# Kernel tuning notes

Hardware: AMD Instinct MI355X
Metric: run time of the kernel (lower is better)

The kernel has to match this reference:

```python
"""Hybrid bidirectional encoder trunk: DEPTH layers of a Hymba-style parallel-head-group block.

Per layer (pre-RMSNorm everywhere, plain residual adds):
  x = x + 1/2 * SwiGLU_1(RMSNorm(x))                       (macaron first half-step FFN)
  h = RMSNorm(x); [q|k|v|u] = h @ W_in                    (one combined input projection)
  a = windowed GQA(q,k,v) over |i-j|<=128 with per-head sink logit and shared T5 relative bias
  s = GLU(GELU(S5_fwd(u) + S5_bwd(u) + D*u))               (bidirectional complex-diagonal MIMO SSM)
  x = x + concat(RMSNorm(a), RMSNorm(s)) @ W_out          (one output projection)
  x = x + 1/2 * SwiGLU_2(RMSNorm(x))                       (macaron second half-step FFN)
Final RMSNorm.
Input x: (BATCH, SEQ, D_MODEL) float32. Output: (BATCH, SEQ, D_MODEL).
"""
import math
import jax, jax.numpy as jnp
from jax import lax

D_MODEL = 1024
BATCH = 8
SEQ = 4096
DEPTH = 4

D_MIX = D_MODEL
N_HEADS = 8
N_KV_HEADS = 2
HEAD_DIM = 64
D_ATTN = N_HEADS * HEAD_DIM
D_KV = N_KV_HEADS * HEAD_DIM
D_SSM = D_MIX - D_ATTN
SSM_GROUP = 16
N_SSM_GROUPS = D_SSM // SSM_GROUP
SSM_STATE = 64
N_DIR = 2
WINDOW = 128
BLOCK = 128
N_BUCKETS = 32
MAX_DISTANCE = 128
D_FF = 2816
D_IN = D_ATTN + 2 * D_KV + D_SSM
EPS = 1e-6
NEG_INF = -1e30


def rms_norm(x, g):
    xf = x.astype(jnp.float32)
    y = xf * lax.rsqrt(jnp.mean(xf * xf, axis=-1, keepdims=True) + EPS)
    return (y * g.astype(jnp.float32)).astype(x.dtype)


def swiglu(x, w_gate, w_up, w_down):
    return (jax.nn.silu(x @ w_gate) * (x @ w_up)) @ w_down


def t5_bucket(rel):
    """Bidirectional T5 bucket of rel = key_pos - query_pos (int32 array)."""
    half = N_BUCKETS // 2
    max_exact = half // 2
    ret = jnp.where(rel > 0, half, 0)
    n = jnp.abs(rel)
    nf = jnp.maximum(n, 1).astype(jnp.float32)
    large = max_exact + (jnp.log(nf / max_exact) / math.log(MAX_DISTANCE / max_exact)
                         * (half - max_exact)).astype(jnp.int32)
    large = jnp.minimum(large, half - 1)
    return ret + jnp.where(n < max_exact, n, large)


def banded_attention(q, k, v, sink, bias):
    """q: (B,L,H,Dh); k,v: (B,L,KV,Dh); sink: (H,); bias: (H,BLOCK,3*BLOCK). Returns (B,L,D_ATTN)."""
    b, l = q.shape[0], q.shape[1]
    nb = l // BLOCK
    grp = N_HEADS // N_KV_HEADS
    qb = q.reshape(b, nb, BLOCK, N_KV_HEADS, grp, HEAD_DIM)

    def windows(t):
        tb = t.reshape(b, nb, BLOCK, N_KV_HEADS, HEAD_DIM)
        pad = jnp.pad(tb, ((0, 0), (1, 1), (0, 0), (0, 0), (0, 0)))
        return jnp.concatenate([pad[:, :-2], pad[:, 1:-1], pad[:, 2:]], axis=2)

    kw, vw = windows(k), windows(v)
    s = jnp.einsum('bnqkgd,bnskd->bnkgqs', qb, kw).astype(jnp.float32) * (HEAD_DIM ** -0.5)
    s = s + bias.astype(jnp.float32).reshape(N_KV_HEADS, grp, BLOCK, 3 * BLOCK)
    qpos = jnp.arange(BLOCK)[:, None]
    kpos = jnp.arange(3 * BLOCK)[None, :] - BLOCK
    in_band = jnp.abs(kpos - qpos) <= WINDOW
    kabs = jnp.arange(nb)[:, None] * BLOCK + kpos
    k_valid = (kabs >= 0) & (kabs < l)
    mask = in_band[None] & k_valid[:, None, :]
    s = jnp.where(mask[None, :, None, None], s, NEG_INF)
    sink_b = sink.astype(jnp.float32).reshape(N_KV_HEADS, grp, 1, 1)
    m = jnp.maximum(jnp.max(s, axis=-1, keepdims=True), sink_b)
    p = jnp.exp(s - m)
    denom = jnp.sum(p, axis=-1, keepdims=True) + jnp.exp(sink_b - m)
    p = (p / denom).astype(v.dtype)
    o = jnp.einsum('bnkgqs,bnskd->bnqkgd', p, vw)
    return o.reshape(b, l, D_ATTN)


def _scan_combine(e1, e2):
    a1r, a1i, b1r, b1i = e1
    a2r, a2i, b2r, b2i = e2
    return (a2r * a1r - a2i * a1i,
            a2r * a1i + a2i * a1r,
            a2r * b1r - a2i * b1i + b2r,
            a2r * b1i + a2i * b1r + b2i)


def s5_direction(u, a_re, a_im, log_dt, b_re, b_im, c_re, c_im, reverse):
    """u: (B,L,G,H) f32; a: (G,P); log_dt: (G,); b: (G,P,H); c: (G,H,P). Returns Re(C state): (B,L,G,H)."""
    dt = jnp.exp(log_dt)[:, None]
    mag = jnp.exp(dt * a_re)
    ab_re = mag * jnp.cos(dt * a_im)
    ab_im = mag * jnp.sin(dt * a_im)
    den = a_re * a_re + a_im * a_im
    nr, ni = ab_re - 1.0, ab_im
    k_re = (nr * a_re + ni * a_im) / den
    k_im = (ni * a_re - nr * a_im) / den
    bb_re = k_re[..., None] * b_re - k_im[..., None] * b_im
    bb_im = k_re[..., None] * b_im + k_im[..., None] * b_re
    x_re = jnp.einsum('blgh,gph->blgp', u, bb_re)
    x_im = jnp.einsum('blgh,gph->blgp', u, bb_im)
    shape = x_re.shape
    elems = (jnp.broadcast_to(ab_re, shape), jnp.broadcast_to(ab_im, shape), x_re, x_im)
    _, _, s_re, s_im = lax.associative_scan(_scan_combine, elems, reverse=reverse, axis=1)
    return jnp.einsum('blgp,ghp->blgh', s_re, c_re) - jnp.einsum('blgp,ghp->blgh', s_im, c_im)


def s5_mixer(u, a_re, a_im, log_dt, b_re, b_im, c_re, c_im, d, w_glu, b_glu):
    """u: (B,L,D_SSM). Direction-stacked params have leading dim 2 (fwd, bwd). Returns (B,L,D_SSM)."""
    bsz, l = u.shape[0], u.shape[1]
    f32 = jnp.float32
    uf = u.astype(f32)
    ug = uf.reshape(bsz, l, N_SSM_GROUPS, SSM_GROUP)
    y = jnp.zeros_like(ug)
    for di, rev in ((0, False), (1, True)):
        y = y + s5_direction(ug, a_re[di].astype(f32), a_im[di].astype(f32), log_dt[di].astype(f32),
                             b_re[di].astype(f32), b_im[di].astype(f32),
                             c_re[di].astype(f32), c_im[di].astype(f32), rev)
    y = y.reshape(bsz, l, D_SSM) + d.astype(f32) * uf
    z = jax.nn.gelu(y)
    out = z * jax.nn.sigmoid(z @ w_glu.astype(f32) + b_glu.astype(f32))
    return out.astype(u.dtype)


def setup_inputs(seed: int = 0) -> dict:
    key = jax.random.key(seed)
    ks = iter(jax.random.split(key, 40))
    f32 = jnp.float32

    def nrm(shape, scale):
        return jax.random.normal(next(ks), shape, f32) * scale

    def gain(shape):
        return 1.0 + 0.02 * jax.random.normal(next(ks), shape, f32)

    L, D, G, P, H = DEPTH, D_MODEL, N_SSM_GROUPS, SSM_STATE, SSM_GROUP
    a_re_init = -0.5 * jnp.ones((L, N_DIR, G, P), f32)
    a_im_init = jnp.broadcast_to(jnp.pi * jnp.arange(P, dtype=f32), (L, N_DIR, G, P))
    return {
        "x": nrm((BATCH, SEQ, D), 1.0),
        "rel_bias_table": nrm((N_BUCKETS, N_HEADS), 0.5),
        "ffn1_norm": gain((L, D)),
        "ffn1_w_gate": nrm((L, D, D_FF), D ** -0.5),
        "ffn1_w_up": nrm((L, D, D_FF), D ** -0.5),
        "ffn1_w_down": nrm((L, D_FF, D), D_FF ** -0.5),
        "mix_norm": gain((L, D)),
        "w_in": nrm((L, D, D_IN), D ** -0.5),
        "attn_sink": nrm((L, N_HEADS), 0.5),
        "ssm_a_re": a_re_init - 0.02 * jnp.abs(jax.random.normal(next(ks), (L, N_DIR, G, P), f32)),
        "ssm_a_im": a_im_init + 0.01 * jax.random.normal(next(ks), (L, N_DIR, G, P), f32),
        "ssm_log_dt": jax.random.uniform(next(ks), (L, N_DIR, G), f32, math.log(1e-3), math.log(1e-1)),
        "ssm_b_re": nrm((L, N_DIR, G, P, H), (2.0 * H) ** -0.5),
        "ssm_b_im": nrm((L, N_DIR, G, P, H), (2.0 * H) ** -0.5),
        "ssm_c_re": nrm((L, N_DIR, G, H, P), (2.0 * P) ** -0.5),
        "ssm_c_im": nrm((L, N_DIR, G, H, P), (2.0 * P) ** -0.5),
        "ssm_d": nrm((L, D_SSM), 1.0),
        "ssm_w_glu": nrm((L, D_SSM, D_SSM), D_SSM ** -0.5),
        "ssm_b_glu": nrm((L, D_SSM), 0.01),
        "attn_out_norm": gain((L, D_ATTN)),
        "ssm_out_norm": gain((L, D_SSM)),
        "w_out": nrm((L, D_MIX, D), D_MIX ** -0.5),
        "ffn2_norm": gain((L, D)),
        "ffn2_w_gate": nrm((L, D, D_FF), D ** -0.5),
        "ffn2_w_up": nrm((L, D, D_FF), D ** -0.5),
        "ffn2_w_down": nrm((L, D_FF, D), D_FF ** -0.5),
        "final_norm": gain((D,)),
    }


def reference(x, rel_bias_table, ffn1_norm, ffn1_w_gate, ffn1_w_up, ffn1_w_down, mix_norm, w_in,
              attn_sink, ssm_a_re, ssm_a_im, ssm_log_dt, ssm_b_re, ssm_b_im, ssm_c_re, ssm_c_im,
              ssm_d, ssm_w_glu, ssm_b_glu, attn_out_norm, ssm_out_norm, w_out, ffn2_norm,
              ffn2_w_gate, ffn2_w_up, ffn2_w_down, final_norm):
    bsz, l = x.shape[0], x.shape[1]
    rel = (jnp.arange(3 * BLOCK)[None, :] - BLOCK) - jnp.arange(BLOCK)[:, None]
    bias = jnp.transpose(rel_bias_table[t5_bucket(rel)], (2, 0, 1))
    split_pts = [D_ATTN, D_ATTN + D_KV, D_ATTN + 2 * D_KV]
    for i in range(DEPTH):
        x = x + 0.5 * swiglu(rms_norm(x, ffn1_norm[i]), ffn1_w_gate[i], ffn1_w_up[i], ffn1_w_down[i])
        h = rms_norm(x, mix_norm[i])
        proj = h @ w_in[i]
        q, k, v, u = jnp.split(proj, split_pts, axis=-1)
        attn = banded_attention(q.reshape(bsz, l, N_HEADS, HEAD_DIM),
                                k.reshape(bsz, l, N_KV_HEADS, HEAD_DIM),
                                v.reshape(bsz, l, N_KV_HEADS, HEAD_DIM),
                                attn_sink[i], bias)
        ssm = s5_mixer(u, ssm_a_re[i], ssm_a_im[i], ssm_log_dt[i], ssm_b_re[i], ssm_b_im[i],
                       ssm_c_re[i], ssm_c_im[i], ssm_d[i], ssm_w_glu[i], ssm_b_glu[i])
        mixed = jnp.concatenate([rms_norm(attn, attn_out_norm[i]), rms_norm(ssm, ssm_out_norm[i])], axis=-1)
        x = x + mixed @ w_out[i]
        x = x + 0.5 * swiglu(rms_norm(x, ffn2_norm[i]), ffn2_w_gate[i], ffn2_w_up[i], ffn2_w_down[i])
    return rms_norm(x, final_norm)
```

## Files before the change

kernel.hip:

```cpp
#include <hip/hip_runtime.h>
#include <hip/hip_cooperative_groups.h>
#include <cstdio>
#include <cstdint>
namespace cg = cooperative_groups;
namespace pg8 {
#define PG8_LAS __attribute__((address_space(3)))
typedef unsigned short bf16_t;
typedef short bf16x8 __attribute__((ext_vector_type(8)));
typedef float f32x4 __attribute__((ext_vector_type(4)));
typedef unsigned u32x4 __attribute__((ext_vector_type(4)));
constexpr int BM = 256, BK = 64, HALF = 128, HTB = HALF * BK * 2  , STAGE_BYTES = 8 * HTB, NXCD = 8, WGM = 8;

__host__ __device__ __forceinline__ int lds_byte(int r, int c) { const int st = (r >> 4) * 2 + (c >> 5), rr = r & 15, cc = c & 31, ob = rr * 64 + cc * 2; return st * 1024 + (ob ^ (((ob >> 9) & 1) << 5)); }
__host__ __device__ __forceinline__ void stage_rc(int b, int& R, int& C) { const int st = b / 1024, sb = b % 1024, swz = sb ^ (((sb >> 9) & 1) << 5); R = (st >> 1) * 16 + swz / 64; C = (st & 1) * 32 + (swz % 64) / 2; }
__host__ __device__ __forceinline__ int perm32(int rho) { const int n = rho >> 4, i = rho & 15; return 8 * (i >> 2) + 4 * n + (i & 3); }

struct Unit { int pm, pn; };
struct Gemm { const bf16_t* A; const bf16_t* Bt; int M, N, K; };

struct StaticOrder {
    int nM, nN, nwg, G, c;
    __host__ __device__ void init(int M, int N, int G_, int c_) { nM = M / BM; nN = N / BM; nwg = nM * nN; G = G_; c = c_; }
    __host__ __device__ bool next(int i, Unit& u) const {
        const long L = (long)i * G + c; if (L >= nwg) return false;
        int wgid = (int)L; { const int q = nwg / NXCD, r = nwg % NXCD, xcd = wgid % NXCD, off = wgid / NXCD; wgid = (xcd < r ? xcd * (q + 1) : r * (q + 1) + (xcd - r) * q) + off; }
        const int nig = WGM * nN, gid = wgid / nig, fm = gid * WGM, gsz = (nM - fm) < WGM ? (nM - fm) : WGM;
        u.pm = fm + ((wgid % nig) % gsz); u.pn = (wgid % nig) / gsz; return true;
    }
    __device__ __forceinline__ void a_ready(const Unit&) const {}
    __device__ __forceinline__ void done(const Unit&) const {}
};

typedef float f32x2 __attribute__((ext_vector_type(2)));
typedef __bf16 bf16x2_t __attribute__((ext_vector_type(2)));
__device__ __forceinline__ unsigned cvt_pk_bf16(float lo, float hi) { const f32x2 v = {lo, hi}; return __builtin_bit_cast(unsigned, __builtin_convertvector(v, bf16x2_t)); }
typedef unsigned u32x2 __attribute__((ext_vector_type(2)));
constexpr float RMS_EPS = 1e-6f;
__device__ __forceinline__ float bf_lo(unsigned w) { return __uint_as_float(w << 16); }
__device__ __forceinline__ float bf_hi(unsigned w) { return __uint_as_float(w & 0xffff0000u); }
__device__ __forceinline__ float fast_sigmoid(float v) { return __builtin_amdgcn_rcpf(1.0f + __builtin_amdgcn_exp2f(-1.4426950408889634f * v)); }
__device__ __forceinline__ float row_rstd16(const float* ssq, int row, int fq) {
    const f32x4 v = *(const f32x4*)(ssq + ((size_t)fq * 32768 + row) * 4);
    float s = (v[0] + v[1]) + (v[2] + v[3]);
    s += __shfl_xor(s, 16); s += __shfl_xor(s, 32);
    return __builtin_amdgcn_rsqf(s * (1.0f / 1024.0f) + RMS_EPS);
}
__device__ __forceinline__ float row_rstd8(const float* ssq2, int row, int fq) {
    const f32x2 v = *(const f32x2*)(ssq2 + ((size_t)(fq & 1) * 32768 + row) * 4 + 2 * (fq >> 1));
    float s = v[0] + v[1];
    s += __shfl_xor(s, 16); s += __shfl_xor(s, 32);
    return __builtin_amdgcn_rsqf(s * (1.0f / 512.0f) + RMS_EPS);
}

struct EpiSwiGLU {
    static constexpr bool PERM = true, AFTER_DRAIN = false;
    bf16_t* H; const float* ssq;
    __device__ __forceinline__ void operator()(const f32x4 (&acc)[2][2][4][2], const Unit& u, int wr, int wc, int fr, int fq) const {
        const int row0 = u.pm * BM + wr * 64 + fr, hc = u.pn * 128 + wc * 32 + 8 * fq;
#pragma unroll
        for (int ai = 0; ai < 2; ++ai)
#pragma unroll
            for (int m = 0; m < 4; ++m) {
                const int row = row0 + ai * HALF + m * 16;
                const float rs = row_rstd16(ssq, row, fq);
                float o[8];
#pragma unroll
                for (int n = 0; n < 2; ++n)
#pragma unroll
                    for (int j = 0; j < 4; ++j) { const float g = acc[ai][0][m][n][j] * rs, up = acc[ai][1][m][n][j] * rs; o[4 * n + j] = g * fast_sigmoid(g) * up; }
                u32x4 w; w.x = cvt_pk_bf16(o[0], o[1]); w.y = cvt_pk_bf16(o[2], o[3]); w.z = cvt_pk_bf16(o[4], o[5]); w.w = cvt_pk_bf16(o[6], o[7]);
                *(u32x4*)(H + (size_t)row * 2816 + hc) = w;
            }
    }
};

template <bool ROWSCALE, bool FINAL> struct EpiResid {
    static constexpr bool PERM = false, AFTER_DRAIN = false;
    float* x; bf16_t* xb; float* ssq; const float* ssq2; float scale;
    __device__ __forceinline__ void operator()(const f32x4 (&acc)[2][2][4][2], const Unit& u, int wr, int wc, int fr, int fq) const {
        const int row0 = u.pm * BM + wr * 64 + fr, col0 = u.pn * BM + wc * 32 + 4 * fq;
#pragma unroll
        for (int ai = 0; ai < 2; ++ai)
#pragma unroll
            for (int m = 0; m < 4; ++m) {
                const int row = row0 + ai * HALF + m * 16;
                float sc = scale; if (ROWSCALE) sc = row_rstd8(ssq2, row, fq);
                float ss = 0.f;
#pragma unroll
                for (int bj = 0; bj < 2; ++bj)
#pragma unroll
                    for (int n = 0; n < 2; ++n) {
                        const size_t off = (size_t)row * 1024 + col0 + bj * HALF + n * 16;
                        const f32x4 xv = *(const f32x4*)(x + off);
                        const f32x4 o = xv + acc[ai][bj][m][n] * sc;
                        *(f32x4*)(x + off) = o;
                        if (FINAL) { u32x2 w; w.x = cvt_pk_bf16(o[0], o[1]); w.y = cvt_pk_bf16(o[2], o[3]); *(u32x2*)(xb + off) = w;
                            ss += (o[0] * o[0] + o[1] * o[1]) + (o[2] * o[2] + o[3] * o[3]); }
                    }
                if (FINAL) { ss += __shfl_xor(ss, 16); ss += __shfl_xor(ss, 32); if (fq == 0) ssq[((size_t)u.pn * 32768 + row) * 4 + wc] = ss; }
            }
    }
};

struct EpiProj {
    static constexpr bool PERM = true, AFTER_DRAIN = false;
    bf16_t* proj; bf16_t* vT; const float* ssq;
    __device__ __forceinline__ void operator()(const f32x4 (&acc)[2][2][4][2], const Unit& u, int wr, int wc, int fr, int fq) const {
        const int row0 = u.pm * BM + wr * 64 + fr;
#pragma unroll
        for (int ai = 0; ai < 2; ++ai)
#pragma unroll
            for (int m = 0; m < 4; ++m) {
                const int row = row0 + ai * HALF + m * 16;
                const float rs = row_rstd16(ssq, row, fq);
#pragma unroll
                for (int bj = 0; bj < 2; ++bj) {
                    const f32x4 v0 = acc[ai][bj][m][0] * rs, v1 = acc[ai][bj][m][1] * rs;
                    u32x4 w; w.x = cvt_pk_bf16(v0[0], v0[1]); w.y = cvt_pk_bf16(v0[2], v0[3]); w.z = cvt_pk_bf16(v1[0], v1[1]); w.w = cvt_pk_bf16(v1[2], v1[3]);
                    if (u.pn == 2 && bj == 1) {
                        const int vc = wc * 32 + 8 * fq, b = row >> 12, t = row & 4095;
                        bf16_t* dst = vT + ((size_t)(b * 2 + (vc >> 6)) * 64 + (vc & 63)) * 4096 + t;
                        dst[0 * 4096] = (bf16_t)(w.x & 0xffffu); dst[1 * 4096] = (bf16_t)(w.x >> 16);
                        dst[2 * 4096] = (bf16_t)(w.y & 0xffffu); dst[3 * 4096] = (bf16_t)(w.y >> 16);
                        dst[4 * 4096] = (bf16_t)(w.z & 0xffffu); dst[5 * 4096] = (bf16_t)(w.z >> 16);
                        dst[6 * 4096] = (bf16_t)(w.w & 0xffffu); dst[7 * 4096] = (bf16_t)(w.w >> 16);
                    } else {
                        *(u32x4*)(proj + (size_t)row * 1280 + u.pn * BM + bj * HALF + wc * 32 + 8 * fq) = w;
                    }
                }
            }
    }
};

struct EpiGlu {
    static constexpr bool PERM = true, AFTER_DRAIN = false;
    const bf16_t* z; bf16_t* s; const float* bglu; float* ssq2;
    __device__ __forceinline__ void operator()(const f32x4 (&acc)[2][2][4][2], const Unit& u, int wr, int wc, int fr, int fq) const {
        const int row0 = u.pm * BM + wr * 64 + fr;
#pragma unroll
        for (int ai = 0; ai < 2; ++ai)
#pragma unroll
            for (int m = 0; m < 4; ++m) {
                const int row = row0 + ai * HALF + m * 16;
                float ss = 0.f;
#pragma unroll
                for (int bj = 0; bj < 2; ++bj) {
                    const int c0 = u.pn * BM + bj * HALF + wc * 32 + 8 * fq;
                    const u32x4 zw = *(const u32x4*)(z + (size_t)row * 512 + c0);
                    const f32x4 b0 = *(const f32x4*)(bglu + c0), b1 = *(const f32x4*)(bglu + c0 + 4);
                    const f32x4 a0 = acc[ai][bj][m][0] + b0, a1 = acc[ai][bj][m][1] + b1;
                    float o[8];
                    o[0] = bf_lo(zw.x) * fast_sigmoid(a0[0]); o[1] = bf_hi(zw.x) * fast_sigmoid(a0[1]);
                    o[2] = bf_lo(zw.y) * fast_sigmoid(a0[2]); o[3] = bf_hi(zw.y) * fast_sigmoid(a0[3]);
                    o[4] = bf_lo(zw.z) * fast_sigmoid(a1[0]); o[5] = bf_hi(zw.z) * fast_sigmoid(a1[1]);
                    o[6] = bf_lo(zw.w) * fast_sigmoid(a1[2]); o[7] = bf_hi(zw.w) * fast_sigmoid(a1[3]);
#pragma unroll
                    for (int j = 0; j < 8; ++j) ss += o[j] * o[j];
                    u32x4 w; w.x = cvt_pk_bf16(o[0], o[1]); w.y = cvt_pk_bf16(o[2], o[3]); w.z = cvt_pk_bf16(o[4], o[5]); w.w = cvt_pk_bf16(o[6], o[7]);
                    *(u32x4*)(s + (size_t)row * 512 + c0) = w;
                }
                ss += __shfl_xor(ss, 16); ss += __shfl_xor(ss, 32); if (fq == 0) ssq2[((size_t)u.pn * 32768 + row) * 4 + wc] = ss;
            }
    }
};
template <class Epi, class Sched, bool ALIGN_EPI = false, bool SP2 = false>
__device__ __forceinline__ void gemm_phase(PG8_LAS unsigned char* lds, const Gemm g, const Sched& S, const Epi& E) {
    int tid_ = threadIdx.x; asm volatile("" : "+v"(tid_));
    const int tid = tid_, wid = __builtin_amdgcn_readfirstlane(tid >> 6), lane = tid & 63, wr = wid >> 2, wc = wid & 3, fr = lane & 15, fq = lane >> 4;
    const int K = g.K, nt = K / BK;
    unsigned voffA[2], voffB[2];
#pragma unroll
    for (int i = 0; i < 2; ++i) { int R, C; stage_rc(tid * 16 + i * 8192, R, C); const int Rb = Epi::PERM ? ((R & ~31) + perm32(R & 31)) : R;
        voffA[i] = (unsigned)(R * K + C) * 2u; voffB[i] = (unsigned)(Rb * K + C) * 2u; }
    const size_t kstep = (size_t)(BK * 2);
    const size_t hstep = (size_t)HALF * K * 2;
    const size_t tstep = 2 * hstep;
    const unsigned ldsw = (unsigned)wid * 1024u;
    const int aoff = lds_byte(wr * 64 + fr, fq * 8), boff = lds_byte(wc * 32 + fr, fq * 8);
#define PG8_SA(b, h) (((b) * 2 + (h)) * HTB)
#define PG8_SB(b, h) ((4 + (b) * 2 + (h)) * HTB)
#define PG8_STAGE(bufoff, gbase, voff) do { _Pragma("unroll") for (int _i = 0; _i < 2; ++_i) \
        __builtin_amdgcn_global_load_lds((const unsigned*)((const char*)(gbase) + (voff)[_i]), (PG8_LAS unsigned*)(lds + (bufoff) + ldsw + _i * 8192), 16, 0, 0); } while (0)
#define PG8_LDA(dst, b, h) do { _Pragma("unroll") for (int m = 0; m < 4; ++m) _Pragma("unroll") for (int k = 0; k < 2; ++k) dst[m][k] = *(const PG8_LAS bf16x8*)(lds + PG8_SA(b, h) + aoff + m * 2048 + k * 1024); } while (0)
#define PG8_LDB(dst, b, h) do { _Pragma("unroll") for (int n = 0; n < 2; ++n) _Pragma("unroll") for (int k = 0; k < 2; ++k) dst[n][k] = *(const PG8_LAS bf16x8*)(lds + PG8_SB(b, h) + boff + n * 2048 + k * 1024); } while (0)
#define PG8_MMA(ai, bj, At, Bt) do { __builtin_amdgcn_s_setprio(1); _Pragma("unroll") for (int m = 0; m < 4; ++m) _Pragma("unroll") for (int n = 0; n < 2; ++n) _Pragma("unroll") for (int k = 0; k < 2; ++k) \
        acc[ai][bj][m][n] = __builtin_amdgcn_mfma_f32_16x16x32_bf16(Bt[n][k], At[m][k], acc[ai][bj][m][n], 0, 0, 0); __builtin_amdgcn_s_setprio(0); } while (0)
#define PG8_WAIT_V(n) asm volatile("s_waitcnt vmcnt(" #n ")" ::: "memory")
#define PG8_WAIT_L(n) asm volatile("s_waitcnt lgkmcnt(" #n ")" ::: "memory")
#define PG8_BAR __builtin_amdgcn_s_barrier()
#define PG8_SCHED __builtin_amdgcn_sched_barrier(0)
    Unit cur, nxt; int ui = 0;
    if (!S.next(0, cur)) return;
    f32x4 acc[2][2][4][2];
#pragma unroll
    for (int a = 0; a < 2; ++a)
#pragma unroll
        for (int b = 0; b < 2; ++b)
#pragma unroll
            for (int m = 0; m < 4; ++m)
#pragma unroll
                for (int n = 0; n < 2; ++n) acc[a][b][m][n] = (f32x4){0.f, 0.f, 0.f, 0.f};
    bf16x8 At[4][2], B0[2][2], B1[2][2];
    const char* cA = (const char*)g.A + (size_t)cur.pm * tstep; const char* cB = (const char*)g.Bt + (size_t)cur.pn * tstep;
    S.a_ready(cur);
    if constexpr (SP2) {
        PG8_STAGE(PG8_SB(0, 0), cB, voffB); PG8_STAGE(PG8_SB(0, 1), cB + hstep, voffB); PG8_STAGE(PG8_SA(0, 0), cA, voffA); PG8_STAGE(PG8_SA(0, 1), cA + hstep, voffA);
        if (wr == 1) PG8_BAR;
        PG8_WAIT_V(2); PG8_BAR;
        PG8_STAGE(PG8_SB(1, 0), cB + kstep, voffB); PG8_STAGE(PG8_SA(1, 0), cA + kstep, voffA); PG8_STAGE(PG8_SB(1, 1), cB + hstep + kstep, voffB);
        PG8_WAIT_V(6); PG8_BAR;
    } else {
        PG8_STAGE(PG8_SB(0, 0), cB, voffB); PG8_STAGE(PG8_SA(0, 0), cA, voffA); PG8_STAGE(PG8_SB(0, 1), cB + hstep, voffB); PG8_STAGE(PG8_SA(0, 1), cA + hstep, voffA);
        if (wr == 1) PG8_BAR;
        PG8_WAIT_V(4); PG8_BAR;
        PG8_STAGE(PG8_SB(1, 0), cB + kstep, voffB); PG8_STAGE(PG8_SA(1, 0), cA + kstep, voffA); PG8_STAGE(PG8_SB(1, 1), cB + hstep + kstep, voffB);
        PG8_WAIT_V(6); PG8_BAR;
    }
    for (;;) {
        const bool has_next = S.next(ui + 1, nxt);
        const char* nA = has_next ? (const char*)g.A + (size_t)nxt.pm * tstep : cA; const char* nB = has_next ? (const char*)g.Bt + (size_t)nxt.pn * tstep : cB;
        for (int t = 0; t < nt; t += 2) {
            const bool last = (t == nt - 2);
            const char* a1 = cA + (size_t)(t + 1) * kstep;
            const char* a2 = last ? nA : cA + (size_t)(t + 2) * kstep; const char* b2 = last ? nB : cB + (size_t)(t + 2) * kstep;
            const char* a3 = a2 + kstep; const char* b3 = b2 + kstep;
            if (last && has_next) S.a_ready(nxt);
            if constexpr (SP2) {
            PG8_LDB(B0, 0, 0); PG8_LDB(B1, 0, 1); PG8_SCHED; PG8_LDA(At, 0, 0); PG8_STAGE(PG8_SA(1, 1), a1 + hstep, voffA);
            PG8_WAIT_V(8); PG8_WAIT_L(0); PG8_BAR; PG8_MMA(0, 0, At, B0); PG8_MMA(0, 1, At, B1); PG8_BAR; PG8_SCHED;
            PG8_LDA(At, 0, 1); PG8_STAGE(PG8_SB(0, 0), b2, voffB); PG8_STAGE(PG8_SB(0, 1), b2 + hstep, voffB); PG8_STAGE(PG8_SA(0, 0), a2, voffA);
            PG8_WAIT_V(8); PG8_WAIT_L(0); PG8_BAR; PG8_MMA(1, 0, At, B0); PG8_MMA(1, 1, At, B1); PG8_BAR; PG8_SCHED;
            PG8_LDB(B0, 1, 0); PG8_LDB(B1, 1, 1); PG8_SCHED; PG8_LDA(At, 1, 0); PG8_STAGE(PG8_SA(0, 1), a2 + hstep, voffA);
            PG8_WAIT_V(8); PG8_WAIT_L(0); PG8_BAR; PG8_MMA(0, 0, At, B0); PG8_MMA(0, 1, At, B1); PG8_BAR; PG8_SCHED;
            PG8_LDA(At, 1, 1); PG8_STAGE(PG8_SB(1, 0), b3, voffB); PG8_STAGE(PG8_SB(1, 1), b3 + hstep, voffB); PG8_STAGE(PG8_SA(1, 0), a3, voffA);
            PG8_WAIT_V(8); PG8_WAIT_L(0); PG8_BAR; PG8_MMA(1, 0, At, B0); PG8_MMA(1, 1, At, B1); PG8_BAR; PG8_SCHED;
            } else {
            PG8_LDB(B0, 0, 0); PG8_SCHED; PG8_LDA(At, 0, 0); PG8_STAGE(PG8_SA(1, 1), a1 + hstep, voffA);
            PG8_WAIT_L(8); PG8_BAR; PG8_WAIT_L(0); PG8_MMA(0, 0, At, B0); PG8_BAR; PG8_SCHED;
            PG8_LDB(B1, 0, 1); PG8_STAGE(PG8_SB(0, 0), b2, voffB);
            PG8_BAR; PG8_WAIT_L(0); PG8_MMA(0, 1, At, B1); PG8_BAR;
            PG8_LDA(At, 0, 1); PG8_STAGE(PG8_SA(0, 0), a2, voffA);
            PG8_BAR; PG8_WAIT_L(0); PG8_MMA(1, 0, At, B0); PG8_BAR; PG8_SCHED;
            PG8_STAGE(PG8_SB(0, 1), b2 + hstep, voffB);
            PG8_WAIT_V(6); PG8_BAR; PG8_MMA(1, 1, At, B1); PG8_BAR;
            PG8_LDB(B0, 1, 0); PG8_SCHED; PG8_LDA(At, 1, 0); PG8_STAGE(PG8_SA(0, 1), a2 + hstep, voffA);
            PG8_WAIT_L(8); PG8_BAR; PG8_WAIT_L(0); PG8_MMA(0, 0, At, B0); PG8_BAR; PG8_SCHED;
            PG8_LDB(B1, 1, 1); PG8_STAGE(PG8_SB(1, 0), b3, voffB);
            PG8_BAR; PG8_WAIT_L(0); PG8_MMA(0, 1, At, B1); PG8_BAR;
            PG8_LDA(At, 1, 1); PG8_STAGE(PG8_SA(1, 0), a3, voffA);
            PG8_BAR; PG8_WAIT_L(0); PG8_MMA(1, 0, At, B0); PG8_BAR; PG8_SCHED;
            PG8_STAGE(PG8_SB(1, 1), b3 + hstep, voffB);
            PG8_WAIT_V(6); PG8_BAR; PG8_MMA(1, 1, At, B1); PG8_BAR;
            }
        }
        if constexpr (ALIGN_EPI) { if (wr == 0) PG8_BAR; }
        if constexpr (!Epi::AFTER_DRAIN) { E(acc, cur, wr, wc, fr, fq); S.done(cur); }
        if (!has_next) break;
#pragma unroll
        for (int a = 0; a < 2; ++a)
#pragma unroll
            for (int b = 0; b < 2; ++b)
#pragma unroll
                for (int m = 0; m < 4; ++m)
#pragma unroll
                    for (int n = 0; n < 2; ++n) acc[a][b][m][n] = (f32x4){0.f, 0.f, 0.f, 0.f};
        cur = nxt; cA = nA; cB = nB; ++ui;
        if constexpr (ALIGN_EPI) { if (wr == 1) PG8_BAR; }
    }
    PG8_WAIT_V(0);
    if constexpr (!ALIGN_EPI) { if (wr == 0) PG8_BAR; }
    PG8_BAR;
    if constexpr (Epi::AFTER_DRAIN) { E.fused(acc, cur, wr, wc, fr, fq, lds, wid, lane); S.done(cur); }
#undef PG8_SA
#undef PG8_SB
#undef PG8_STAGE
#undef PG8_LDA
#undef PG8_LDB
#undef PG8_MMA
#undef PG8_WAIT_V
#undef PG8_WAIT_L
#undef PG8_BAR
#undef PG8_SCHED
}
}

#ifndef DIAG_NOCARRY
#define DIAG_NOCARRY 0
#endif
#ifndef DUP_MIX
#define DUP_MIX 0
#endif
#ifndef DUP_G1
#define DUP_G1 0
#endif
#ifndef DIAG_MIXER
#define DIAG_MIXER 1
#endif
#define LAS __attribute__((address_space(3)))
typedef unsigned short bf16;
typedef short bf16x8 __attribute__((ext_vector_type(8)));
typedef short s16x4 __attribute__((ext_vector_type(4)));
typedef float f32x2 __attribute__((ext_vector_type(2)));
typedef float f32x4 __attribute__((ext_vector_type(4)));
typedef float f32x16 __attribute__((ext_vector_type(16)));
typedef unsigned u32x2 __attribute__((ext_vector_type(2)));
typedef unsigned u32x4 __attribute__((ext_vector_type(4)));

constexpr int NT = 32768, SEQ = 4096, DM = 1024, DFF = 2816, DIN = 1280, NLAYER = 4;
constexpr float LOG2E = 1.4426950408889634f;
constexpr int NWAVES = 8, NTHREADS = 512;
constexpr int LDS_BYTES = 147456;
constexpr size_t MiB = 1u << 20;
constexpr size_t W_GU1 = 0, W_D1 = W_GU1 + (size_t)5632 * 1024 * 2, W_IN = W_D1 + (size_t)1024 * 2816 * 2, W_GLU = W_IN + (size_t)1280 * 1024 * 2,
                 W_OA = W_GLU + (size_t)512 * 512 * 2, W_OS = W_OA + (size_t)1024 * 512 * 2, W_GU2 = W_OS + (size_t)1024 * 512 * 2,
                 W_D2 = W_GU2 + (size_t)5632 * 1024 * 2, W_LAYER = W_D2 + (size_t)1024 * 2816 * 2;
static_assert(W_LAYER == 38 * MiB, "weights per layer");
constexpr size_t WS_W = 0, WS_XB = 152 * MiB, WS_BIG = 216 * MiB, WS_H = WS_BIG, WS_PROJ = WS_BIG, WS_AN = WS_BIG + 80 * MiB, WS_Z = WS_BIG + 112 * MiB, WS_S = WS_BIG + 144 * MiB,
                 WS_VT = 392 * MiB, WS_YSCR = 400 * MiB, WS_SEGE = 464 * MiB, WS_SSQ = 466 * MiB, WS_SSQ2 = 468 * MiB, WS_ABAR = 469 * MiB, WS_APOW = WS_ABAR + 256 * 1024,
                 WS_BB = 470 * MiB, WS_CC = 471 * MiB, WS_CTL = 472 * MiB, CTL_BYTES = 16384, WS_END = 473 * MiB;

struct Args { const float* in[27]; float* out; unsigned char* ws; };

__device__ __forceinline__ unsigned f2bf(float f) { unsigned u = __builtin_bit_cast(unsigned, f); return (u + 0x7fffu + ((u >> 16) & 1u)) >> 16; }
typedef __bf16 bf16x2_t __attribute__((ext_vector_type(2)));
__device__ __forceinline__ unsigned pk2(float lo, float hi) { const f32x2 v = {lo, hi}; return __builtin_bit_cast(unsigned, __builtin_convertvector(v, bf16x2_t)); }
__device__ __forceinline__ float bflo(unsigned w) { return __uint_as_float(w << 16); }
__device__ __forceinline__ float bfhi(unsigned w) { return __uint_as_float(w & 0xffff0000u); }
__device__ __forceinline__ float bf2f(bf16 v) { return __uint_as_float((unsigned)v << 16); }
#define LDS_FENCE() asm volatile("s_waitcnt lgkmcnt(0)" ::: "memory")
__device__ __forceinline__ float wave_sum(float v) {
#pragma unroll
    for (int o = 1; o < 64; o <<= 1) v += __shfl_xor(v, o);
    return v;
}
__device__ __forceinline__ int crow(int r, int hi) { return (r & 3) + 8 * (r >> 2) + 4 * hi; }

__device__ __forceinline__ void tr_item(const float* W, int ldw, int K, bf16* WT, int k0, int n0, int drow0, const float* gain, float cs, LAS float* scr, int lane) {
#pragma unroll 8
    for (int i = 0; i < 32; ++i) { const int kk = 2 * i + (lane >> 5); float v = W[(size_t)(k0 + kk) * ldw + n0 + (lane & 31)] * cs; if (gain) v *= gain[k0 + kk]; scr[kk * 33 + (lane & 31)] = v; }
    LDS_FENCE();
    const int c = lane & 7;
#pragma unroll
    for (int j = 0; j < 4; ++j) { const int n = (lane >> 3) + 8 * j; const LAS float* s = scr + (8 * c) * 33 + n;
        u32x4 o; o.x = pk2(s[0 * 33], s[1 * 33]); o.y = pk2(s[2 * 33], s[3 * 33]); o.z = pk2(s[4 * 33], s[5 * 33]); o.w = pk2(s[6 * 33], s[7 * 33]);
        *(u32x4*)(WT + (size_t)(drow0 + n) * K + k0 + 8 * c) = o; }
    LDS_FENCE();
}
__device__ __forceinline__ void sincos_rr(float th, float& s, float& c) {
    const float k = rintf(th * 0.6366197723675814f);
    float r = fmaf(-k, 1.5707963705062866f, th); r = fmaf(-k, -4.371138828673793e-8f, r);
    const float r2 = r * r;
    const float sp = r + r * r2 * (-1.6666667e-1f + r2 * (8.3333333e-3f + r2 * (-1.9841270e-4f + r2 * 2.7557319e-6f)));
    const float cp = 1.0f + r2 * (-0.5f + r2 * (4.1666667e-2f + r2 * (-1.3888889e-3f + r2 * 2.4801587e-5f)));
    const int q = ((int)k) & 3;
    s = (q == 0) ? sp : (q == 1) ? cp : (q == 2) ? -sp : -cp;
    c = (q == 0) ? cp : (q == 1) ? -sp : (q == 2) ? -cp : sp;
}
__device__ __forceinline__ void prologue(const Args& a, LAS unsigned char* lds, int G) {
    int tid_ = threadIdx.x; asm volatile("" : "+v"(tid_));
    const int tid = tid_, lane = tid & 63, wave = __builtin_amdgcn_readfirstlane(tid >> 6);
    LAS float* scr = (LAS float*)(lds + wave * 16384);
    const int gw = blockIdx.x * NWAVES + wave, NGW = G * NWAVES;
    constexpr int I_GU = 16 * 88, I_D = 44 * 32, I_IN = 16 * 40, I_GLU = 8 * 16, I_O = 8 * 32;
    constexpr int C1 = I_GU, C2 = C1 + I_GU, C3 = C2 + I_D, C4 = C3 + I_IN, C5 = C4 + I_GLU, C6 = C5 + I_O, C7 = C6 + I_O, C8 = C7 + I_GU, C9 = C8 + I_GU, C10 = C9 + I_D;
    for (int it = gw; it < NLAYER * C10; it += NGW) {
        const int l = it / C10; int r = it % C10;
        unsigned char* wl = a.ws + WS_W + (size_t)l * W_LAYER;
        const float* W; int ldw, K, nblk; bf16* WT; const float* gain = nullptr; int mode = 0;
        if (r < C1)       { W = a.in[3] + (size_t)l * 1024 * 2816; ldw = 2816; K = 1024; nblk = 88; WT = (bf16*)(wl + W_GU1); gain = a.in[2] + l * 1024; mode = 1; }
        else if (r < C2)  { r -= C1; W = a.in[4] + (size_t)l * 1024 * 2816; ldw = 2816; K = 1024; nblk = 88; WT = (bf16*)(wl + W_GU1); gain = a.in[2] + l * 1024; mode = 2; }
        else if (r < C3)  { r -= C2; W = a.in[5] + (size_t)l * 2816 * 1024; ldw = 1024; K = 2816; nblk = 32; WT = (bf16*)(wl + W_D1); }
        else if (r < C4)  { r -= C3; W = a.in[7] + (size_t)l * 1024 * 1280; ldw = 1280; K = 1024; nblk = 40; WT = (bf16*)(wl + W_IN); gain = a.in[6] + l * 1024; mode = 3; }
        else if (r < C5)  { r -= C4; W = a.in[17] + (size_t)l * 512 * 512; ldw = 512; K = 512; nblk = 16; WT = (bf16*)(wl + W_GLU); }
        else if (r < C6)  { r -= C5; W = a.in[21] + (size_t)l * 1024 * 1024; ldw = 1024; K = 512; nblk = 32; WT = (bf16*)(wl + W_OA); gain = a.in[19] + l * 512; }
        else if (r < C7)  { r -= C6; W = a.in[21] + (size_t)l * 1024 * 1024 + (size_t)512 * 1024; ldw = 1024; K = 512; nblk = 32; WT = (bf16*)(wl + W_OS); gain = a.in[20] + l * 512; }
        else if (r < C8)  { r -= C7; W = a.in[23] + (size_t)l * 1024 * 2816; ldw = 2816; K = 1024; nblk = 88; WT = (bf16*)(wl + W_GU2); gain = a.in[22] + l * 1024; mode = 1; }
        else if (r < C9)  { r -= C8; W = a.in[24] + (size_t)l * 1024 * 2816; ldw = 2816; K = 1024; nblk = 88; WT = (bf16*)(wl + W_GU2); gain = a.in[22] + l * 1024; mode = 2; }
        else              { r -= C9; W = a.in[25] + (size_t)l * 2816 * 1024; ldw = 1024; K = 2816; nblk = 32; WT = (bf16*)(wl + W_D2); }
        const int kb = r / nblk, nb = r % nblk, k0 = 64 * kb, n0 = 32 * nb;
        int drow0 = n0; float cs = 1.0f;
        if (mode == 1) drow0 = 256 * (n0 >> 7) + (n0 & 127);
        else if (mode == 2) drow0 = 256 * (n0 >> 7) + 128 + (n0 & 127);
        else if (mode == 3 && n0 < 512) cs = 0.125f * LOG2E;
        tr_item(W, ldw, K, WT, k0, n0, drow0, gain, cs, scr, lane);
    }
    {
        const float* x = a.in[0]; float* xo = a.out; bf16* xb = (bf16*)(a.ws + WS_XB); float* ssq = (float*)(a.ws + WS_SSQ);
        for (int m = gw; m < NT; m += NGW) {
            const f32x4* xr = (const f32x4*)(x + (size_t)m * DM) + lane; f32x4* orow = (f32x4*)(xo + (size_t)m * DM) + lane; u32x2* brow = (u32x2*)(xb + (size_t)m * DM) + lane;
            float s = 0.f;
#pragma unroll
            for (int j = 0; j < 4; ++j) { const f32x4 v = xr[64 * j]; orow[64 * j] = v; u32x2 w; w.x = pk2(v[0], v[1]); w.y = pk2(v[2], v[3]); brow[64 * j] = w; s += (v[0] * v[0] + v[1] * v[1]) + (v[2] * v[2] + v[3] * v[3]); }
            s = wave_sum(s);
            if (lane < 16) ssq[((size_t)(lane >> 2) * NT + m) * 4 + (lane & 3)] = (lane == 0) ? s : 0.f;
        }
    }
    {
        f32x2* AB = (f32x2*)(a.ws + WS_ABAR); f32x2* AP = (f32x2*)(a.ws + WS_APOW); bf16* BB = (bf16*)(a.ws + WS_BB); bf16* CC = (bf16*)(a.ws + WS_CC);
        for (int cb = gw; cb < NLAYER * 2 * 32; cb += NGW) {
            const int p = lane;
            const float dt = __expf(a.in[11][cb]);
            const float are = a.in[9][cb * 64 + p], aim = a.in[10][cb * 64 + p];
            const float mag = __expf(dt * are); float sn, cs; sincos_rr(dt * aim, sn, cs);
            const float abr = mag * cs, abi = mag * sn;
            const float den = are * are + aim * aim, nr = abr - 1.0f, ni = abi;
            const float kr = (nr * are + ni * aim) / den, ki = (ni * are - nr * aim) / den;
            AB[cb * 64 + p] = (f32x2){abr, abi};
            float pr = abr, pi = abi;
#pragma unroll
            for (int q = 0; q < 9; ++q) { const float t0 = pr * pr - pi * pi, t1 = 2.0f * pr * pi; pr = t0; pi = t1; }
            AP[cb * 64 + p] = (f32x2){pr, pi};
            scr[2 * p] = kr; scr[2 * p + 1] = ki;
            LDS_FENCE();
            const float* bre = a.in[12] + (size_t)cb * 64 * 16; const float* bim = a.in[13] + (size_t)cb * 64 * 16;
            const float* cre = a.in[14] + (size_t)cb * 16 * 64; const float* cim = a.in[15] + (size_t)cb * 16 * 64;
#pragma unroll
            for (int tile = 0; tile < 4; ++tile) {
                const int pp = 32 * (tile & 1) + (lane & 31); const float kr2 = scr[2 * pp], ki2 = scr[2 * pp + 1];
                unsigned w[4];
#pragma unroll
                for (int j2 = 0; j2 < 4; ++j2) { float v[2];
#pragma unroll
                    for (int e = 0; e < 2; ++e) { const int h = 8 * (lane >> 5) + 2 * j2 + e; const float br = bre[pp * 16 + h], bi = bim[pp * 16 + h];
                        v[e] = (tile >> 1) ? (kr2 * bi + ki2 * br) : (kr2 * br - ki2 * bi); }
                    w[j2] = pk2(v[0], v[1]); }
                *(u32x4*)(BB + ((size_t)(cb * 4 + tile) * 64 + lane) * 8) = (u32x4){w[0], w[1], w[2], w[3]};
            }
#pragma unroll
            for (int kk = 0; kk < 4; ++kk) {
                unsigned w[4];
#pragma unroll
                for (int j2 = 0; j2 < 4; ++j2) { const int kap = 32 * kk + 8 * (lane >> 4) + 2 * j2, pp = kap >> 1, h = lane & 15;
                    w[j2] = pk2(cre[h * 64 + pp], -cim[h * 64 + pp]); }
                *(u32x4*)(CC + ((size_t)(cb * 4 + kk) * 64 + lane) * 8) = (u32x4){w[0], w[1], w[2], w[3]};
            }
            LDS_FENCE();
        }
    }
}

__device__ __forceinline__ void attn_phase(const Args& a, LAS unsigned char* lds, int layer, int G) {
    int tid_ = threadIdx.x; asm volatile("" : "+v"(tid_));
    const int tid = tid_, lane = tid & 63, h = __builtin_amdgcn_readfirstlane(tid >> 6), kvh = h >> 2;
    LAS float* biasT = (LAS float*)lds;
    LAS float* red = (LAS float*)(lds + 10240);
    const float* tab = a.in[1];
    for (int e = tid; e < 8 * 320; e += NTHREADS) {
        const int hh = e / 320, ri = e % 320 - 32; float v = -1e30f;
        if (ri >= 0 && ri <= 256) { const int rel = ri - 128, n = rel < 0 ? -rel : rel; int bk = (rel > 0) ? 16 : 0;
            if (n < 8) bk += n; else { int lg = 2 + (31 - __builtin_clz((unsigned)(n * n))); bk += (lg < 15 ? lg : 15); }
            v = tab[bk * 8 + hh] * LOG2E; }
        biasT[e] = v;
    }
    __syncthreads();
    const bf16* proj = (const bf16*)(a.ws + WS_PROJ); const bf16* vT = (const bf16*)(a.ws + WS_VT); bf16* an = (bf16*)(a.ws + WS_AN);
    const float sinkv = a.in[8][layer * 8 + h] * LOG2E;
    const int ql = lane & 31, hi = lane >> 5;
    int par = 0;
    for (int ui = blockIdx.x; ui < 1024; ui += G, par ^= 1) {
        const int b = ui >> 7, q0 = (ui & 127) * 32, rowq = b * SEQ + q0;
        const bf16* qp = proj + (size_t)(rowq + ql) * DIN + h * 64 + 8 * hi;
        bf16x8 qf[4];
#pragma unroll
        for (int kk = 0; kk < 4; ++kk) qf[kk] = *(const bf16x8*)(qp + 16 * kk);
        float m = sinkv, lsum = 1.0f;
        f32x16 o0, o1;
#pragma unroll
        for (int r = 0; r < 16; ++r) { o0[r] = 0.f; o1[r] = 0.f; }
        const bf16* vbase = vT + ((size_t)(b * 2 + kvh) * 64 + ql) * SEQ + 4 * hi;
        for (int kt = 0; kt < 9; ++kt) {
            const int key0 = q0 - 128 + 32 * kt;
            if (key0 < 0 || key0 >= SEQ) continue;
            const bf16* kp = proj + (size_t)(b * SEQ + key0 + ql) * DIN + 512 + kvh * 64 + 8 * hi;
            bf16x8 kf[4];
#pragma unroll
            for (int kk = 0; kk < 4; ++kk) kf[kk] = *(const bf16x8*)(kp + 16 * kk);
            s16x4 vf[2][2][2];
#pragma unroll
            for (int dt = 0; dt < 2; ++dt)
#pragma unroll
                for (int s = 0; s < 2; ++s) { const bf16* vp = vbase + (size_t)(32 * dt) * SEQ + key0 + 16 * s; vf[dt][s][0] = *(const s16x4*)vp; vf[dt][s][1] = *(const s16x4*)(vp + 8); }
            f32x16 st;
#pragma unroll
            for (int r = 0; r < 16; ++r) st[r] = 0.f;
#pragma unroll
            for (int kk = 0; kk < 4; ++kk) st = __builtin_amdgcn_mfma_f32_32x32x16_bf16(kf[kk], qf[kk], st, 0, 0, 0);
            const LAS float* bt = biasT + h * 320 + 32 * kt + 32 - ql + 4 * hi;
            float tmax = -3.0e38f;
#pragma unroll
            for (int r = 0; r < 16; ++r) { st[r] += bt[(r & 3) + 8 * (r >> 2)]; tmax = fmaxf(tmax, st[r]); }
            tmax = fmaxf(tmax, __shfl_xor(tmax, 32));
            const float mnew = fmaxf(m, tmax), alpha = __builtin_amdgcn_exp2f(m - mnew); m = mnew;
            float ps = 0.f;
#pragma unroll
            for (int r = 0; r < 16; ++r) { st[r] = __builtin_amdgcn_exp2f(st[r] - mnew); ps += st[r]; }
            ps += __shfl_xor(ps, 32); lsum = lsum * alpha + ps;
#pragma unroll
            for (int r = 0; r < 16; ++r) { o0[r] *= alpha; o1[r] *= alpha; }
            bf16x8 pf[2];
#pragma unroll
            for (int s = 0; s < 2; ++s) { u32x4 w; w.x = pk2(st[8 * s + 0], st[8 * s + 1]); w.y = pk2(st[8 * s + 2], st[8 * s + 3]); w.z = pk2(st[8 * s + 4], st[8 * s + 5]); w.w = pk2(st[8 * s + 6], st[8 * s + 7]);
                pf[s] = __builtin_bit_cast(bf16x8, w); }
#pragma unroll
            for (int s = 0; s < 2; ++s) {
                bf16x8 v0 = __builtin_shufflevector(vf[0][s][0], vf[0][s][1], 0, 1, 2, 3, 4, 5, 6, 7);
                bf16x8 v1 = __builtin_shufflevector(vf[1][s][0], vf[1][s][1], 0, 1, 2, 3, 4, 5, 6, 7);
                o0 = __builtin_amdgcn_mfma_f32_32x32x16_bf16(v0, pf[s], o0, 0, 0, 0);
                o1 = __builtin_amdgcn_mfma_f32_32x32x16_bf16(v1, pf[s], o1, 0, 0, 0);
            }
        }
        const float inv = 1.0f / lsum;
        float ss = 0.f;
#pragma unroll
        for (int r = 0; r < 16; ++r) { o0[r] *= inv; o1[r] *= inv; ss += o0[r] * o0[r] + o1[r] * o1[r]; }
        ss += __shfl_xor(ss, 32);
        LAS float* rd = red + par * 256;
        if (hi == 0) rd[h * 32 + ql] = ss;
        __syncthreads();
        float tot = 0.f;
#pragma unroll
        for (int hh = 0; hh < 8; ++hh) tot += rd[hh * 32 + ql];
        const float rstd = __builtin_amdgcn_rsqf(tot * (1.0f / 512.0f) + 1e-6f);
        bf16* op = an + (size_t)(rowq + ql) * 512 + h * 64 + 4 * hi;
#pragma unroll
        for (int g4 = 0; g4 < 4; ++g4) {
            u32x2 w0, w1;
            w0.x = pk2(o0[4 * g4] * rstd, o0[4 * g4 + 1] * rstd); w0.y = pk2(o0[4 * g4 + 2] * rstd, o0[4 * g4 + 3] * rstd);
            w1.x = pk2(o1[4 * g4] * rstd, o1[4 * g4 + 1] * rstd); w1.y = pk2(o1[4 * g4 + 2] * rstd, o1[4 * g4 + 3] * rstd);
            *(u32x2*)(op + 8 * g4) = w0; *(u32x2*)(op + 32 + 8 * g4) = w1;
        }
    }
}

constexpr int XS_STRIDE = 68;
template <bool BWD, int MODE  >
__device__ __forceinline__ void ssm_pass(const bf16* proj, int rowbase, int g, const bf16x8* BBp, const bf16x8* CCp, float ar, float ai, float& sr, float& si,
                                         LAS unsigned* XS, int lane, f32x4* ysc, const float* Dp, bf16* zbuf) {
    bf16x8 bb[4], cc[4];
#pragma unroll
    for (int t = 0; t < 4; ++t) { bb[t] = BBp[t * 64 + lane]; if (MODE > 0) cc[t] = CCp[t * 64 + lane]; }
    const int ql = lane & 31, hi = lane >> 5;
    const bf16* up = proj + (size_t)(rowbase + ql) * DIN + 768 + g * 16 + 8 * hi;
    bf16x8 ucur = *(const bf16x8*)(up + (size_t)(BWD ? 15 : 0) * 32 * DIN);
    float dval = 0.f; if (MODE == 2) dval = Dp[g * 16 + (lane & 15)];
    for (int c = 0; c < 16; ++c) {
        const int ch = BWD ? 15 - c : c;
        bf16x8 unext = ucur;
        if (c < 15) unext = *(const bf16x8*)(up + (size_t)(BWD ? ch - 1 : ch + 1) * 32 * DIN);
        f32x16 z16;
#pragma unroll
        for (int r = 0; r < 16; ++r) z16[r] = 0.f;
        const f32x16 x0 = __builtin_amdgcn_mfma_f32_32x32x16_bf16(ucur, bb[0], z16, 0, 0, 0);
        const f32x16 x1 = __builtin_amdgcn_mfma_f32_32x32x16_bf16(ucur, bb[1], z16, 0, 0, 0);
        const f32x16 x2 = __builtin_amdgcn_mfma_f32_32x32x16_bf16(ucur, bb[2], z16, 0, 0, 0);
        const f32x16 x3 = __builtin_amdgcn_mfma_f32_32x32x16_bf16(ucur, bb[3], z16, 0, 0, 0);
#pragma unroll
        for (int r = 0; r < 16; ++r) { const int t = crow(r, hi); XS[t * XS_STRIDE + ql] = pk2(x0[r], x2[r]); XS[t * XS_STRIDE + 32 + ql] = pk2(x1[r], x3[r]); }
        LDS_FENCE();
#pragma unroll
        for (int tt = 0; tt < 32; ++tt) {
            const int t = BWD ? 31 - tt : tt;
            const unsigned v = XS[t * XS_STRIDE + lane];
            const float nr = fmaf(ar, sr, fmaf(-ai, si, bflo(v))), ni = fmaf(ar, si, fmaf(ai, sr, bfhi(v)));
            sr = nr; si = ni;
            if (MODE > 0) XS[t * XS_STRIDE + lane] = pk2(sr, si);
        }
        if (MODE > 0) {
            LDS_FENCE();
            f32x4 y0 = (f32x4){0.f, 0.f, 0.f, 0.f}, y1 = y0;
            if (MODE == 2) { y0 = ysc[(ch * 2 + 0) * 64 + lane]; y1 = ysc[(ch * 2 + 1) * 64 + lane]; }
            const LAS unsigned char* ab = (const LAS unsigned char*)XS + (lane & 15) * (XS_STRIDE * 4) + (lane >> 4) * 16;
#pragma unroll
            for (int kk = 0; kk < 4; ++kk) {
                const bf16x8 a0 = *(const LAS bf16x8*)(ab + kk * 64), a1 = *(const LAS bf16x8*)(ab + 16 * XS_STRIDE * 4 + kk * 64);
                y0 = __builtin_amdgcn_mfma_f32_16x16x32_bf16(a0, cc[kk], y0, 0, 0, 0);
                y1 = __builtin_amdgcn_mfma_f32_16x16x32_bf16(a1, cc[kk], y1, 0, 0, 0);
            }
            if (MODE == 1) { ysc[(ch * 2 + 0) * 64 + lane] = y0; ysc[(ch * 2 + 1) * 64 + lane] = y1; }
            else {
                const int hcol = g * 16 + (lane & 15);
#pragma unroll
                for (int rt = 0; rt < 2; ++rt)
#pragma unroll
                    for (int i = 0; i < 4; ++i) {
                        const int row = rowbase + 32 * ch + 16 * rt + 4 * (lane >> 4) + i;
                        const float uv = bf2f(proj[(size_t)row * DIN + 768 + hcol]);
                        const float y = (rt ? y1[i] : y0[i]) + dval * uv;
                        const float zz = y * __builtin_amdgcn_rcpf(1.0f + __builtin_amdgcn_exp2f(-2.3022082f * (y + 0.044715f * y * y * y)));
                        zbuf[(size_t)row * 512 + hcol] = (bf16)f2bf(zz);
                    }
            }
            LDS_FENCE();
        }
        ucur = unext;
    }
}

__device__ __forceinline__ void ssm_p1(const Args& a, LAS unsigned char* lds, int layer, int G) {
    int tid_ = threadIdx.x; asm volatile("" : "+v"(tid_));
    const int tid = tid_, lane = tid & 63, wave = __builtin_amdgcn_readfirstlane(tid >> 6);
    LAS unsigned* XS = (LAS unsigned*)(lds + 16384 + wave * (32 * XS_STRIDE * 4));
    const bf16* proj = (const bf16*)(a.ws + WS_PROJ);
    const f32x2* AB = (const f32x2*)(a.ws + WS_ABAR); f32x2* SE = (f32x2*)(a.ws + WS_SEGE);
    const int gw = blockIdx.x * NWAVES + wave, NGW = G * NWAVES;
    for (int wt = gw; wt < 4096; wt += NGW) {
        const int dir = wt & 1, seg = (wt >> 1) & 7, g = (wt >> 4) & 31, b = wt >> 9;
        const int cb = (layer * 2 + dir) * 32 + g;
        const f32x2 ab = AB[cb * 64 + lane];
        float sr = 0.f, si = 0.f;
        const bf16x8* BBp = (const bf16x8*)(a.ws + WS_BB) + (size_t)cb * 4 * 64;
        const int rowbase = b * SEQ + seg * 512;
        if (dir) ssm_pass<true, 0>(proj, rowbase, g, BBp, nullptr, ab[0], ab[1], sr, si, XS, lane, nullptr, nullptr, nullptr);
        else     ssm_pass<false, 0>(proj, rowbase, g, BBp, nullptr, ab[0], ab[1], sr, si, XS, lane, nullptr, nullptr, nullptr);
        SE[((size_t)((b * 32 + g) * 2 + dir) * 8 + seg) * 64 + lane] = (f32x2){sr, si};
    }
}
__device__ __forceinline__ void ssm_p3(const Args& a, LAS unsigned char* lds, int layer, int G) {
    int tid_ = threadIdx.x; asm volatile("" : "+v"(tid_));
    const int tid = tid_, lane = tid & 63, wave = __builtin_amdgcn_readfirstlane(tid >> 6);
    LAS unsigned* XS = (LAS unsigned*)(lds + 16384 + wave * (32 * XS_STRIDE * 4));
    const bf16* proj = (const bf16*)(a.ws + WS_PROJ); bf16* zbuf = (bf16*)(a.ws + WS_Z);
    const f32x2* AB = (const f32x2*)(a.ws + WS_ABAR); const f32x2* AP = (const f32x2*)(a.ws + WS_APOW); const f32x2* SE = (const f32x2*)(a.ws + WS_SEGE);
    const int gw = blockIdx.x * NWAVES + wave, NGW = G * NWAVES;
    (void)gw; (void)NGW;
    for (int wg = blockIdx.x; wg < 256; wg += G) {
        const int wt = wg * 8 + wave, g = (wg & 3) * 8 + wave, seg = (wg >> 2) & 7, b = wg >> 5;
        const int rowbase = b * SEQ + seg * 512;
        f32x4* ysc = (f32x4*)(a.ws + WS_YSCR) + (size_t)wt * (16 * 2 * 64);
        {
            const int cb = (layer * 2 + 1) * 32 + g;
            const f32x2 ab = AB[cb * 64 + lane], ap = AP[cb * 64 + lane];
            const f32x2* se = SE + ((size_t)((b * 32 + g) * 2 + 1) * 8) * 64 + lane;
            float sr = 0.f, si = 0.f;
            for (int k = 7; k > seg && !DIAG_NOCARRY; --k) { const f32x2 e = se[k * 64]; const float nr = ap[0] * sr - ap[1] * si + e[0], ni = ap[0] * si + ap[1] * sr + e[1]; sr = nr; si = ni; }
            ssm_pass<true, 1>(proj, rowbase, g, (const bf16x8*)(a.ws + WS_BB) + (size_t)cb * 256, (const bf16x8*)(a.ws + WS_CC) + (size_t)cb * 256, ab[0], ab[1], sr, si, XS, lane, ysc, nullptr, nullptr);
        }
        {
            const int cb = (layer * 2 + 0) * 32 + g;
            const f32x2 ab = AB[cb * 64 + lane], ap = AP[cb * 64 + lane];
            const f32x2* se = SE + ((size_t)((b * 32 + g) * 2 + 0) * 8) * 64 + lane;
            float sr = 0.f, si = 0.f;
            for (int k = 0; k < seg && !DIAG_NOCARRY; ++k) { const f32x2 e = se[k * 64]; const float nr = ap[0] * sr - ap[1] * si + e[0], ni = ap[0] * si + ap[1] * sr + e[1]; sr = nr; si = ni; }
            ssm_pass<false, 2>(proj, rowbase, g, (const bf16x8*)(a.ws + WS_BB) + (size_t)cb * 256, (const bf16x8*)(a.ws + WS_CC) + (size_t)cb * 256, ab[0], ab[1], sr, si, XS, lane, ysc, a.in[16] + layer * 512, zbuf);
        }
    }
}

__device__ __forceinline__ void final_norm(const Args& a, int G) {
    int tid_ = threadIdx.x; asm volatile("" : "+v"(tid_));
    const int tid = tid_, lane = tid & 63, wave = __builtin_amdgcn_readfirstlane(tid >> 6);
    const int gw = blockIdx.x * NWAVES + wave, NGW = G * NWAVES;
    const float* ssq = (const float*)(a.ws + WS_SSQ); const f32x4* gn = (const f32x4*)a.in[26] + lane;
    f32x4 gv[4];
#pragma unroll
    for (int j = 0; j < 4; ++j) gv[j] = gn[64 * j];
    for (int m = gw; m < NT; m += NGW) {
        float s = (lane < 16) ? ssq[((size_t)(lane >> 2) * NT + m) * 4 + (lane & 3)] : 0.f; s = wave_sum(s);
        const float rs = __builtin_amdgcn_rsqf(s * (1.0f / 1024.0f) + 1e-6f);
        f32x4* orow = (f32x4*)(a.out + (size_t)m * DM) + lane;
#pragma unroll
        for (int j = 0; j < 4; ++j) { const f32x4 v = orow[64 * j]; orow[64 * j] = v * rs * gv[j]; }
    }
}

#define XB_TMO      128
#define XB_XCNT(j)  (256  + 64 * (j))
#define XB_XSUB(j)  (1280 + 64 * (j))
#define XB_XGEN(j)  (2304 + 64 * (j))
#define XB_TOP      3328
#define XB_TOPGEN   3392
#define XCD_BAR_WORDS 3456
#define XB_SPIN_CAP (1u << 18)

__device__ __forceinline__ unsigned xb_ld(unsigned* p)              { return __hip_atomic_load(p, __ATOMIC_RELAXED, __HIP_MEMORY_SCOPE_AGENT); }
__device__ __forceinline__ unsigned xb_add(unsigned* p, unsigned v) { return __hip_atomic_fetch_add(p, v, __ATOMIC_RELAXED, __HIP_MEMORY_SCOPE_AGENT); }
__device__ __forceinline__ unsigned xb_xcc_id() { return (unsigned)__builtin_amdgcn_s_getreg((3 << 11) | 20) & 0xFu; }
#define XB_SPIN(cond, bar) do { unsigned _sp = 0; while (cond) { __builtin_amdgcn_s_sleep(1); \
    if ((++_sp & 255u) == 0u) { if (xb_ld(&(bar)[XB_TMO])) break; if (_sp > XB_SPIN_CAP) { atomicAdd(&(bar)[XB_TMO], 1u); break; } } } } while (0)

struct XcdBarrier {
    unsigned* bar; unsigned x;
    volatile LAS unsigned* st;
};

__device__ __forceinline__ XcdBarrier xcd_barrier_post(unsigned* bar, volatile LAS unsigned* st) {
    XcdBarrier b; b.bar = bar; b.x = xb_xcc_id(); b.st = st;
    if (threadIdx.x == 0) (void)xb_add(&bar[XB_XCNT(b.x)], 1u);
    return b;
}
__device__ __forceinline__ void xcd_barrier_complete(unsigned* bar, unsigned x, unsigned& nloc, unsigned& nx) {
    const unsigned G = gridDim.x * gridDim.y * gridDim.z;
    unsigned sum, cnt, mine, sp = 0u;
    for (;;) {
        sum = 0u; cnt = 0u; mine = 0u;
#pragma unroll
        for (unsigned j = 0; j < 16; ++j) { const unsigned c = xb_ld(&bar[XB_XCNT(j)]); sum += c; cnt += (c > 0u) ? 1u : 0u; mine = (j == x) ? c : mine; }
        if (sum == G) break;
        __builtin_amdgcn_s_sleep(1);
        if ((++sp & 255u) == 0u) { if (xb_ld(&bar[XB_TMO])) break; if (sp > XB_SPIN_CAP) { atomicAdd(&bar[XB_TMO], 1u); break; } }
    }
    nloc = mine > 0u ? mine : 1u; nx = cnt > 0u ? cnt : 1u;
}

__device__ __forceinline__ void xcd_barrier(const XcdBarrier& b) {
    asm volatile("s_waitcnt vmcnt(0)" ::: "memory");
    __syncthreads();
    if (threadIdx.x == 0) {
        unsigned* bar = b.bar;
        __builtin_amdgcn_s_waitcnt(0);
        unsigned nloc = b.st[0], nx = b.st[1];
        if (nloc == 0u) { xcd_barrier_complete(bar, b.x, nloc, nx); b.st[0] = nloc; b.st[1] = nx; }
        const unsigned old = xb_add(&bar[XB_XSUB(b.x)], 1u);
        const unsigned gen = old / nloc;
        if (old + 1u == (gen + 1u) * nloc) {
            __builtin_amdgcn_fence(__ATOMIC_RELEASE, "agent");
            asm volatile("s_waitcnt vmcnt(0)" ::: "memory");
            const unsigned og = xb_add(&bar[XB_TOP], 1u);
            const unsigned tg = og / nx;
            if (og + 1u == (tg + 1u) * nx) xb_add(&bar[XB_TOPGEN], 1u);
            else XB_SPIN(xb_ld(&bar[XB_TOPGEN]) == tg, bar);
            __builtin_amdgcn_fence(__ATOMIC_ACQUIRE, "agent");
            xb_add(&bar[XB_XGEN(b.x)], 1u);
            asm volatile("s_waitcnt vmcnt(0)" ::: "memory");
        } else {
            XB_SPIN(xb_ld(&bar[XB_XGEN(b.x)]) == gen, bar);
            __builtin_amdgcn_fence(__ATOMIC_ACQUIRE, "agent");
            asm volatile("s_waitcnt vmcnt(0)" ::: "memory");
        }
    }
    __syncthreads();
}

#define GRID_SYNC() xcd_barrier(xbar)
__global__ void __launch_bounds__(NTHREADS, 2) hymba_fwd(Args a) {
    extern __shared__ __attribute__((aligned(16))) unsigned char lds_raw[];
    LAS unsigned char* lds = (LAS unsigned char*)lds_raw;
    cg::grid_group grid = cg::this_grid();
    const int G = gridDim.x, bid = blockIdx.x;
    volatile LAS unsigned* misc = (volatile LAS unsigned*)(lds + LDS_BYTES - 64);
    if (threadIdx.x < 16) misc[threadIdx.x] = 0u;
    __syncthreads();
    const XcdBarrier xbar = xcd_barrier_post((unsigned*)(a.ws + WS_CTL), misc);
    grid.sync();
    unsigned char* ws = a.ws;
    float* xf = a.out; pg8::bf16_t* xb = (pg8::bf16_t*)(ws + WS_XB);
    float* ssq = (float*)(ws + WS_SSQ); float* ssq2 = (float*)(ws + WS_SSQ2);
    pg8::bf16_t* Hb = (pg8::bf16_t*)(ws + WS_H); pg8::bf16_t* projb = (pg8::bf16_t*)(ws + WS_PROJ); pg8::bf16_t* vTb = (pg8::bf16_t*)(ws + WS_VT);
    pg8::bf16_t* anb = (pg8::bf16_t*)(ws + WS_AN); pg8::bf16_t* zb = (pg8::bf16_t*)(ws + WS_Z); pg8::bf16_t* sb = (pg8::bf16_t*)(ws + WS_S);

    prologue(a, lds, G);
    GRID_SYNC();
    for (int st = 0; st < 2 * NLAYER; ++st) {
        const int layer = st >> 1, second = st & 1;
        const unsigned char* wl = ws + WS_W + (size_t)layer * W_LAYER;
        {
            pg8::Gemm g{xb, (const pg8::bf16_t*)(wl + (second ? W_GU2 : W_GU1)), NT, 2 * DFF, DM}; pg8::StaticOrder S; S.init(NT, 2 * DFF, G, bid);
            pg8::EpiSwiGLU E{Hb, ssq};
            for (int rep = 0; rep < 1 + DUP_G1; ++rep) {
            pg8::gemm_phase<pg8::EpiSwiGLU, pg8::StaticOrder, true, true>(lds, g, S, E);
            GRID_SYNC(); }
            pg8::Gemm g2{Hb, (const pg8::bf16_t*)(wl + (second ? W_D2 : W_D1)), NT, DM, DFF}; pg8::StaticOrder S2; S2.init(NT, DM, G, bid);
            pg8::EpiResid<false, true> E2{xf, xb, ssq, nullptr, 0.5f};
            pg8::gemm_phase<pg8::EpiResid<false, true>, pg8::StaticOrder, true, true>(lds, g2, S2, E2);
            GRID_SYNC();
        }
        if (!second && DIAG_MIXER) {
            {
                pg8::Gemm g{xb, (const pg8::bf16_t*)(wl + W_IN), NT, DIN, DM}; pg8::StaticOrder S; S.init(NT, DIN, G, bid);
                pg8::EpiProj E{projb, vTb, ssq};
                pg8::gemm_phase<pg8::EpiProj, pg8::StaticOrder, true, true>(lds, g, S, E);
                GRID_SYNC();
            }
            for (int rep = 0; rep < 1 + DUP_MIX; ++rep) {
            if (DUP_MIX != 3) attn_phase(a, lds, layer, G);
            if (DUP_MIX != 2) ssm_p1(a, lds, layer, G);
            GRID_SYNC();
            if (DUP_MIX != 2) ssm_p3(a, lds, layer, G);
            GRID_SYNC();
            }
            if (DIAG_MIXER != 2) {
                pg8::Gemm g{zb, (const pg8::bf16_t*)(wl + W_GLU), NT, 512, 512}; pg8::StaticOrder S; S.init(NT, 512, G, bid);
                pg8::EpiGlu E{zb, sb, a.in[18] + layer * 512, ssq2};
                pg8::gemm_phase<pg8::EpiGlu, pg8::StaticOrder, true, true>(lds, g, S, E);
                GRID_SYNC();
            }
            {
                pg8::Gemm g{anb, (const pg8::bf16_t*)(wl + W_OA), NT, DM, 512}; pg8::StaticOrder S; S.init(NT, DM, G, bid);
                if (DIAG_MIXER == 1) { pg8::EpiResid<false, false> E{xf, xb, ssq, nullptr, 1.0f};
                pg8::gemm_phase<pg8::EpiResid<false, false>, pg8::StaticOrder, true, true>(lds, g, S, E); }
                if (DIAG_MIXER == 2) { pg8::EpiResid<false, true> E{xf, xb, ssq, nullptr, 1.0f};
                pg8::gemm_phase<pg8::EpiResid<false, true>, pg8::StaticOrder, true, true>(lds, g, S, E); }
                if (DIAG_MIXER != 2) { pg8::Gemm g2{sb, (const pg8::bf16_t*)(wl + W_OS), NT, DM, 512};
                pg8::EpiResid<true, true> E2{xf, xb, ssq, ssq2, 1.0f};
                pg8::gemm_phase<pg8::EpiResid<true, true>, pg8::StaticOrder, true, true>(lds, g2, S, E2); }
                GRID_SYNC();
            }
        }
    }
    final_norm(a, G);
}

extern "C" void kernel_launch(void* const* d_in, const int* in_sizes, int n_in, void* d_out, int out_size, void* d_ws, size_t ws_size, hipStream_t stream) {
    static int grid = 0;
    if (grid == 0) {
        if (n_in != 27 || out_size != NT * DM || ws_size < WS_END) { fprintf(stderr, "kernel_launch: unexpected shapes: n_in %d out %d ws %zu (need %zu)\n", n_in, out_size, ws_size, (size_t)WS_END); grid = -1; return; }
        int dev = 0, cus = 0, per_cu = 0;
        hipGetDevice(&dev); hipDeviceGetAttribute(&cus, hipDeviceAttributeMultiprocessorCount, dev);
        hipFuncSetAttribute((const void*)hymba_fwd, hipFuncAttributeMaxDynamicSharedMemorySize, LDS_BYTES);
        hipOccupancyMaxActiveBlocksPerMultiprocessor(&per_cu, (const void*)hymba_fwd, NTHREADS, LDS_BYTES);
        if (per_cu < 1) { fprintf(stderr, "kernel_launch: occupancy query says %d blocks per CU\n", per_cu); per_cu = 1; }
        (void)hipGetLastError();
        grid = cus * per_cu;
        fprintf(stderr, "kernel_launch: grid %d (%d CUs x %d)\n", grid, cus, per_cu);
    }
    if (grid < 0) return;
    if (hipMemsetAsync((char*)d_ws + WS_CTL, 0, CTL_BYTES, stream) != hipSuccess) { fprintf(stderr, "kernel_launch: memset of the barrier words failed\n"); return; }
    Args a{};
    for (int i = 0; i < 27; ++i) a.in[i] = (const float*)d_in[i];
    a.out = (float*)d_out; a.ws = (unsigned char*)d_ws;
    void* args[] = {&a};
    hipError_t e = hipLaunchCooperativeKernel((const void*)hymba_fwd, dim3(grid), dim3(NTHREADS), args, LDS_BYTES, stream);
    if (e != hipSuccess) fprintf(stderr, "cooperative launch failed: %s (grid %d)\n", hipGetErrorString(e), grid);
}
```

Before: 7.588 ms.

## Merge attention and SSM output projections into one K=1024 GEMM

The attention and SSM output projections are fused into a single GEMM with K=1024 over a concatenated mixed buffer. The attention phase now runs after the GLU GEMM and pre-scales its rows by the inverse of the SSM row RMS, so that one row-scaled residual epilogue applies to both halves. Kernel arguments are re-read from the kernarg segment instead of being kept live in registers, and the epilogues hoist their row-rstd loads and residual loads into batches. The aim is to drop one GEMM phase and its extra pass over x, and to lower register pressure. In exchange, attention is serialized after the SSM GLU instead of overlapping with ssm_p1, and a mid-K scaling hook is added that is not used by default.

Result: no change. 7.452 ms (-1.8%).

```diff
diff --git a/kernel.hip b/kernel.hip
--- a/kernel.hip
+++ b/kernel.hip
@@ -53,16 +53,19 @@
 }
 
 struct EpiSwiGLU {
-    static constexpr bool PERM = true, AFTER_DRAIN = false;
+    static constexpr bool PERM = true, AFTER_DRAIN = false, MIDK = false;
     bf16_t* H; const float* ssq;
     __device__ __forceinline__ void operator()(const f32x4 (&acc)[2][2][4][2], const Unit& u, int wr, int wc, int fr, int fq) const {
         const int row0 = u.pm * BM + wr * 64 + fr, hc = u.pn * 128 + wc * 32 + 8 * fq;
+        float rsv[8];
+#pragma unroll
+        for (int i = 0; i < 8; ++i) rsv[i] = row_rstd16(ssq, row0 + (i >> 2) * HALF + (i & 3) * 16, fq);
 #pragma unroll
         for (int ai = 0; ai < 2; ++ai)
 #pragma unroll
             for (int m = 0; m < 4; ++m) {
                 const int row = row0 + ai * HALF + m * 16;
-                const float rs = row_rstd16(ssq, row, fq);
+                const float rs = rsv[ai * 4 + m];
                 float o[8];
 #pragma unroll
                 for (int n = 0; n < 2; ++n)
@@ -74,45 +77,74 @@
     }
 };
 
-template <bool ROWSCALE, bool FINAL> struct EpiResid {
-    static constexpr bool PERM = false, AFTER_DRAIN = false;
+template <bool ROWSCALE, bool FINAL, bool MIDK_ = false> struct EpiResid {
+    static constexpr bool PERM = false, AFTER_DRAIN = false, MIDK = MIDK_;
     float* x; bf16_t* xb; float* ssq; const float* ssq2; float scale;
+    __device__ __forceinline__ void mid(f32x4 (&acc)[2][2][4][2], const Unit& u, int wr, int wc, int fr, int fq) const {
+        const int row0 = u.pm * BM + wr * 64 + fr;
+#pragma unroll
+        for (int ai = 0; ai < 2; ++ai) {
+            float iv[4];
+#pragma unroll
+            for (int m = 0; m < 4; ++m) iv[m] = 1.0f / row_rstd8(ssq2, row0 + ai * HALF + m * 16, fq);
+#pragma unroll
+            for (int m = 0; m < 4; ++m)
+#pragma unroll
+                for (int bj = 0; bj < 2; ++bj)
+#pragma unroll
+                    for (int n = 0; n < 2; ++n) acc[ai][bj][m][n] *= iv[m];
+            asm volatile("" ::: "memory");
+        }
+    }
     __device__ __forceinline__ void operator()(const f32x4 (&acc)[2][2][4][2], const Unit& u, int wr, int wc, int fr, int fq) const {
         const int row0 = u.pm * BM + wr * 64 + fr, col0 = u.pn * BM + wc * 32 + 4 * fq;
-#pragma unroll
-        for (int ai = 0; ai < 2; ++ai)
+        float scv[8];
+#pragma unroll
+        for (int i = 0; i < 8; ++i) scv[i] = ROWSCALE ? row_rstd8(ssq2, row0 + (i >> 2) * HALF + (i & 3) * 16, fq) : scale;
+#pragma unroll
+        for (int ai = 0; ai < 2; ++ai) {
+            f32x4 xv[4][2][2];
+#pragma unroll
+            for (int m = 0; m < 4; ++m)
+#pragma unroll
+                for (int bj = 0; bj < 2; ++bj)
+#pragma unroll
+                    for (int n = 0; n < 2; ++n) xv[m][bj][n] = *(const f32x4*)(x + (size_t)(row0 + ai * HALF + m * 16) * 1024 + col0 + bj * HALF + n * 16);
 #pragma unroll
             for (int m = 0; m < 4; ++m) {
                 const int row = row0 + ai * HALF + m * 16;
-                float sc = scale; if (ROWSCALE) sc = row_rstd8(ssq2, row, fq);
+                const float sc = scv[ai * 4 + m];
                 float ss = 0.f;
 #pragma unroll
                 for (int bj = 0; bj < 2; ++bj)
 #pragma unroll
                     for (int n = 0; n < 2; ++n) {
                         const size_t off = (size_t)row * 1024 + col0 + bj * HALF + n * 16;
-                        const f32x4 xv = *(const f32x4*)(x + off);
-                        const f32x4 o = xv + acc[ai][bj][m][n] * sc;
+                        const f32x4 o = xv[m][bj][n] + acc[ai][bj][m][n] * sc;
                         *(f32x4*)(x + off) = o;
                         if (FINAL) { u32x2 w; w.x = cvt_pk_bf16(o[0], o[1]); w.y = cvt_pk_bf16(o[2], o[3]); *(u32x2*)(xb + off) = w;
                             ss += (o[0] * o[0] + o[1] * o[1]) + (o[2] * o[2] + o[3] * o[3]); }
                     }
                 if (FINAL) { ss += __shfl_xor(ss, 16); ss += __shfl_xor(ss, 32); if (fq == 0) ssq[((size_t)u.pn * 32768 + row) * 4 + wc] = ss; }
             }
+        }
     }
 };
 
 struct EpiProj {
-    static constexpr bool PERM = true, AFTER_DRAIN = false;
+    static constexpr bool PERM = true, AFTER_DRAIN = false, MIDK = false;
     bf16_t* proj; bf16_t* vT; const float* ssq;
     __device__ __forceinline__ void operator()(const f32x4 (&acc)[2][2][4][2], const Unit& u, int wr, int wc, int fr, int fq) const {
         const int row0 = u.pm * BM + wr * 64 + fr;
+        float rsv[8];
+#pragma unroll
+        for (int i = 0; i < 8; ++i) rsv[i] = row_rstd16(ssq, row0 + (i >> 2) * HALF + (i & 3) * 16, fq);
 #pragma unroll
         for (int ai = 0; ai < 2; ++ai)
 #pragma unroll
             for (int m = 0; m < 4; ++m) {
                 const int row = row0 + ai * HALF + m * 16;
-                const float rs = row_rstd16(ssq, row, fq);
+                const float rs = rsv[ai * 4 + m];
 #pragma unroll
                 for (int bj = 0; bj < 2; ++bj) {
                     const f32x4 v0 = acc[ai][bj][m][0] * rs, v1 = acc[ai][bj][m][1] * rs;
@@ -133,7 +165,7 @@
 };
 
 struct EpiGlu {
-    static constexpr bool PERM = true, AFTER_DRAIN = false;
+    static constexpr bool PERM = true, AFTER_DRAIN = false, MIDK = false;
     const bf16_t* z; bf16_t* s; const float* bglu; float* ssq2;
     __device__ __forceinline__ void operator()(const f32x4 (&acc)[2][2][4][2], const Unit& u, int wr, int wc, int fr, int fq) const {
         const int row0 = u.pm * BM + wr * 64 + fr;
@@ -157,7 +189,7 @@
 #pragma unroll
                     for (int j = 0; j < 8; ++j) ss += o[j] * o[j];
                     u32x4 w; w.x = cvt_pk_bf16(o[0], o[1]); w.y = cvt_pk_bf16(o[2], o[3]); w.z = cvt_pk_bf16(o[4], o[5]); w.w = cvt_pk_bf16(o[6], o[7]);
-                    *(u32x4*)(s + (size_t)row * 512 + c0) = w;
+                    *(u32x4*)(s + (size_t)row * 1024 + 512 + c0) = w;
                 }
                 ss += __shfl_xor(ss, 16); ss += __shfl_xor(ss, 32); if (fq == 0) ssq2[((size_t)u.pn * 32768 + row) * 4 + wc] = ss;
             }
@@ -225,6 +257,7 @@
             const char* a2 = last ? nA : cA + (size_t)(t + 2) * kstep; const char* b2 = last ? nB : cB + (size_t)(t + 2) * kstep;
             const char* a3 = a2 + kstep; const char* b3 = b2 + kstep;
             if (last && has_next) S.a_ready(nxt);
+            if constexpr (Epi::MIDK) { if (t == (nt >> 1)) E.mid(acc, cur, wr, wc, fr, fq); }
             if constexpr (SP2) {
             PG8_LDB(B0, 0, 0); PG8_LDB(B1, 0, 1); PG8_SCHED; PG8_LDA(At, 0, 0); PG8_STAGE(PG8_SA(1, 1), a1 + hstep, voffA);
             PG8_WAIT_V(8); PG8_WAIT_L(0); PG8_BAR; PG8_MMA(0, 0, At, B0); PG8_MMA(0, 1, At, B1); PG8_BAR; PG8_SCHED;
@@ -287,8 +320,14 @@
 #ifndef DIAG_NOCARRY
 #define DIAG_NOCARRY 0
 #endif
-#ifndef DUP_MIX
-#define DUP_MIX 0
+#ifndef N_ATT
+#define N_ATT 1
+#endif
+#ifndef N_P1
+#define N_P1 1
+#endif
+#ifndef N_P3
+#define N_P3 1
 #endif
 #ifndef DUP_G1
 #define DUP_G1 0
@@ -315,11 +354,26 @@
                  W_OA = W_GLU + (size_t)512 * 512 * 2, W_OS = W_OA + (size_t)1024 * 512 * 2, W_GU2 = W_OS + (size_t)1024 * 512 * 2,
                  W_D2 = W_GU2 + (size_t)5632 * 1024 * 2, W_LAYER = W_D2 + (size_t)1024 * 2816 * 2;
 static_assert(W_LAYER == 38 * MiB, "weights per layer");
-constexpr size_t WS_W = 0, WS_XB = 152 * MiB, WS_BIG = 216 * MiB, WS_H = WS_BIG, WS_PROJ = WS_BIG, WS_AN = WS_BIG + 80 * MiB, WS_Z = WS_BIG + 112 * MiB, WS_S = WS_BIG + 144 * MiB,
+constexpr size_t WS_W = 0, WS_XB = 152 * MiB, WS_BIG = 216 * MiB, WS_H = WS_BIG, WS_PROJ = WS_BIG, WS_MIX = WS_BIG + 80 * MiB, WS_Z = WS_BIG + 144 * MiB,
                  WS_VT = 392 * MiB, WS_YSCR = 400 * MiB, WS_SEGE = 464 * MiB, WS_SSQ = 466 * MiB, WS_SSQ2 = 468 * MiB, WS_ABAR = 469 * MiB, WS_APOW = WS_ABAR + 256 * 1024,
                  WS_BB = 470 * MiB, WS_CC = 471 * MiB, WS_CTL = 472 * MiB, CTL_BYTES = 16384, WS_END = 473 * MiB;
 
 struct Args { const float* in[27]; float* out; unsigned char* ws; };
+__device__ __forceinline__ const float* inptr(int k) {
+    typedef const float* cfp;
+    const __attribute__((address_space(4))) char* kp = (const __attribute__((address_space(4))) char*)__builtin_amdgcn_kernarg_segment_ptr();
+    int off = k * 8; asm volatile("" : "+s"(off));
+    return *(const __attribute__((address_space(4))) cfp*)(kp + off);
+}
+#define INP(k) inptr(k)
+__device__ __forceinline__ unsigned char* kptr(int off0) {
+    typedef unsigned char* ucp;
+    const __attribute__((address_space(4))) char* kp = (const __attribute__((address_space(4))) char*)__builtin_amdgcn_kernarg_segment_ptr();
+    int off = off0; asm volatile("" : "+s"(off));
+    return *(const __attribute__((address_space(4))) ucp*)(kp + off);
+}
+#define WSPTR() kptr(224)
+#define OUTPTR() ((float*)kptr(216))
 
 __device__ __forceinline__ unsigned f2bf(float f) { unsigned u = __builtin_bit_cast(unsigned, f); return (u + 0x7fffu + ((u >> 16) & 1u)) >> 16; }
 typedef __bf16 bf16x2_t __attribute__((ext_vector_type(2)));
@@ -365,18 +419,18 @@
     constexpr int C1 = I_GU, C2 = C1 + I_GU, C3 = C2 + I_D, C4 = C3 + I_IN, C5 = C4 + I_GLU, C6 = C5 + I_O, C7 = C6 + I_O, C8 = C7 + I_GU, C9 = C8 + I_GU, C10 = C9 + I_D;
     for (int it = gw; it < NLAYER * C10; it += NGW) {
         const int l = it / C10; int r = it % C10;
-        unsigned char* wl = a.ws + WS_W + (size_t)l * W_LAYER;
+        unsigned char* wl = WSPTR() + WS_W + (size_t)l * W_LAYER;
         const float* W; int ldw, K, nblk; bf16* WT; const float* gain = nullptr; int mode = 0;
-        if (r < C1)       { W = a.in[3] + (size_t)l * 1024 * 2816; ldw = 2816; K = 1024; nblk = 88; WT = (bf16*)(wl + W_GU1); gain = a.in[2] + l * 1024; mode = 1; }
-        else if (r < C2)  { r -= C1; W = a.in[4] + (size_t)l * 1024 * 2816; ldw = 2816; K = 1024; nblk = 88; WT = (bf16*)(wl + W_GU1); gain = a.in[2] + l * 1024; mode = 2; }
-        else if (r < C3)  { r -= C2; W = a.in[5] + (size_t)l * 2816 * 1024; ldw = 1024; K = 2816; nblk = 32; WT = (bf16*)(wl + W_D1); }
-        else if (r < C4)  { r -= C3; W = a.in[7] + (size_t)l * 1024 * 1280; ldw = 1280; K = 1024; nblk = 40; WT = (bf16*)(wl + W_IN); gain = a.in[6] + l * 1024; mode = 3; }
-        else if (r < C5)  { r -= C4; W = a.in[17] + (size_t)l * 512 * 512; ldw = 512; K = 512; nblk = 16; WT = (bf16*)(wl + W_GLU); }
-        else if (r < C6)  { r -= C5; W = a.in[21] + (size_t)l * 1024 * 1024; ldw = 1024; K = 512; nblk = 32; WT = (bf16*)(wl + W_OA); gain = a.in[19] + l * 512; }
-        else if (r < C7)  { r -= C6; W = a.in[21] + (size_t)l * 1024 * 1024 + (size_t)512 * 1024; ldw = 1024; K = 512; nblk = 32; WT = (bf16*)(wl + W_OS); gain = a.in[20] + l * 512; }
-        else if (r < C8)  { r -= C7; W = a.in[23] + (size_t)l * 1024 * 2816; ldw = 2816; K = 1024; nblk = 88; WT = (bf16*)(wl + W_GU2); gain = a.in[22] + l * 1024; mode = 1; }
-        else if (r < C9)  { r -= C8; W = a.in[24] + (size_t)l * 1024 * 2816; ldw = 2816; K = 1024; nblk = 88; WT = (bf16*)(wl + W_GU2); gain = a.in[22] + l * 1024; mode = 2; }
-        else              { r -= C9; W = a.in[25] + (size_t)l * 2816 * 1024; ldw = 1024; K = 2816; nblk = 32; WT = (bf16*)(wl + W_D2); }
+        if (r < C1)       { W = INP(3) + (size_t)l * 1024 * 2816; ldw = 2816; K = 1024; nblk = 88; WT = (bf16*)(wl + W_GU1); gain = INP(2) + l * 1024; mode = 1; }
+        else if (r < C2)  { r -= C1; W = INP(4) + (size_t)l * 1024 * 2816; ldw = 2816; K = 1024; nblk = 88; WT = (bf16*)(wl + W_GU1); gain = INP(2) + l * 1024; mode = 2; }
+        else if (r < C3)  { r -= C2; W = INP(5) + (size_t)l * 2816 * 1024; ldw = 1024; K = 2816; nblk = 32; WT = (bf16*)(wl + W_D1); }
+        else if (r < C4)  { r -= C3; W = INP(7) + (size_t)l * 1024 * 1280; ldw = 1280; K = 1024; nblk = 40; WT = (bf16*)(wl + W_IN); gain = INP(6) + l * 1024; mode = 3; }
+        else if (r < C5)  { r -= C4; W = INP(17) + (size_t)l * 512 * 512; ldw = 512; K = 512; nblk = 16; WT = (bf16*)(wl + W_GLU); }
+        else if (r < C6)  { r -= C5; W = INP(21) + (size_t)l * 1024 * 1024; ldw = 1024; K = 1024; nblk = 32; WT = (bf16*)(wl + W_OA); gain = INP(19) + l * 512; }
+        else if (r < C7)  { r -= C6; W = INP(21) + (size_t)l * 1024 * 1024 + (size_t)512 * 1024; ldw = 1024; K = 1024; nblk = 32; WT = (bf16*)(wl + W_OA) + 512; gain = INP(20) + l * 512; }
+        else if (r < C8)  { r -= C7; W = INP(23) + (size_t)l * 1024 * 2816; ldw = 2816; K = 1024; nblk = 88; WT = (bf16*)(wl + W_GU2); gain = INP(22) + l * 1024; mode = 1; }
+        else if (r < C9)  { r -= C8; W = INP(24) + (size_t)l * 1024 * 2816; ldw = 2816; K = 1024; nblk = 88; WT = (bf16*)(wl + W_GU2); gain = INP(22) + l * 1024; mode = 2; }
+        else              { r -= C9; W = INP(25) + (size_t)l * 2816 * 1024; ldw = 1024; K = 2816; nblk = 32; WT = (bf16*)(wl + W_D2); }
         const int kb = r / nblk, nb = r % nblk, k0 = 64 * kb, n0 = 32 * nb;
         int drow0 = n0; float cs = 1.0f;
         if (mode == 1) drow0 = 256 * (n0 >> 7) + (n0 & 127);
@@ -385,7 +439,7 @@
         tr_item(W, ldw, K, WT, k0, n0, drow0, gain, cs, scr, lane);
     }
     {
-        const float* x = a.in[0]; float* xo = a.out; bf16* xb = (bf16*)(a.ws + WS_XB); float* ssq = (float*)(a.ws + WS_SSQ);
+        const float* x = INP(0); float* xo = OUTPTR(); bf16* xb = (bf16*)(WSPTR() + WS_XB); float* ssq = (float*)(WSPTR() + WS_SSQ);
         for (int m = gw; m < NT; m += NGW) {
             const f32x4* xr = (const f32x4*)(x + (size_t)m * DM) + lane; f32x4* orow = (f32x4*)(xo + (size_t)m * DM) + lane; u32x2* brow = (u32x2*)(xb + (size_t)m * DM) + lane;
             float s = 0.f;
@@ -396,11 +450,11 @@
         }
     }
     {
-        f32x2* AB = (f32x2*)(a.ws + WS_ABAR); f32x2* AP = (f32x2*)(a.ws + WS_APOW); bf16* BB = (bf16*)(a.ws + WS_BB); bf16* CC = (bf16*)(a.ws + WS_CC);
+        f32x2* AB = (f32x2*)(WSPTR() + WS_ABAR); f32x2* AP = (f32x2*)(WSPTR() + WS_APOW); bf16* BB = (bf16*)(WSPTR() + WS_BB); bf16* CC = (bf16*)(WSPTR() + WS_CC);
         for (int cb = gw; cb < NLAYER * 2 * 32; cb += NGW) {
             const int p = lane;
-            const float dt = __expf(a.in[11][cb]);
-            const float are = a.in[9][cb * 64 + p], aim = a.in[10][cb * 64 + p];
+            const float dt = __expf(INP(11)[cb]);
+            const float are = INP(9)[cb * 64 + p], aim = INP(10)[cb * 64 + p];
             const float mag = __expf(dt * are); float sn, cs; sincos_rr(dt * aim, sn, cs);
             const float abr = mag * cs, abi = mag * sn;
             const float den = are * are + aim * aim, nr = abr - 1.0f, ni = abi;
@@ -412,8 +466,8 @@
             AP[cb * 64 + p] = (f32x2){pr, pi};
             scr[2 * p] = kr; scr[2 * p + 1] = ki;
             LDS_FENCE();
-            const float* bre = a.in[12] + (size_t)cb * 64 * 16; const float* bim = a.in[13] + (size_t)cb * 64 * 16;
-            const float* cre = a.in[14] + (size_t)cb * 16 * 64; const float* cim = a.in[15] + (size_t)cb * 16 * 64;
+            const float* bre = INP(12) + (size_t)cb * 64 * 16; const float* bim = INP(13) + (size_t)cb * 64 * 16;
+            const float* cre = INP(14) + (size_t)cb * 16 * 64; const float* cim = INP(15) + (size_t)cb * 16 * 64;
 #pragma unroll
             for (int tile = 0; tile < 4; ++tile) {
                 const int pp = 32 * (tile & 1) + (lane & 31); const float kr2 = scr[2 * pp], ki2 = scr[2 * pp + 1];
@@ -444,7 +498,7 @@
     const int tid = tid_, lane = tid & 63, h = __builtin_amdgcn_readfirstlane(tid >> 6), kvh = h >> 2;
     LAS float* biasT = (LAS float*)lds;
     LAS float* red = (LAS float*)(lds + 10240);
-    const float* tab = a.in[1];
+    const float* tab = INP(1);
     for (int e = tid; e < 8 * 320; e += NTHREADS) {
         const int hh = e / 320, ri = e % 320 - 32; float v = -1e30f;
         if (ri >= 0 && ri <= 256) { const int rel = ri - 128, n = rel < 0 ? -rel : rel; int bk = (rel > 0) ? 16 : 0;
@@ -453,8 +507,8 @@
         biasT[e] = v;
     }
     __syncthreads();
-    const bf16* proj = (const bf16*)(a.ws + WS_PROJ); const bf16* vT = (const bf16*)(a.ws + WS_VT); bf16* an = (bf16*)(a.ws + WS_AN);
-    const float sinkv = a.in[8][layer * 8 + h] * LOG2E;
+    const bf16* proj = (const bf16*)(WSPTR() + WS_PROJ); const bf16* vT = (const bf16*)(WSPTR() + WS_VT); bf16* an = (bf16*)(WSPTR() + WS_MIX); const float* ssq2p = (const float*)(WSPTR() + WS_SSQ2);
+    const float sinkv = INP(8)[layer * 8 + h] * LOG2E;
     const int ql = lane & 31, hi = lane >> 5;
     int par = 0;
     for (int ui = blockIdx.x; ui < 1024; ui += G, par ^= 1) {
@@ -520,8 +574,10 @@
         float tot = 0.f;
 #pragma unroll
         for (int hh = 0; hh < 8; ++hh) tot += rd[hh * 32 + ql];
-        const float rstd = __builtin_amdgcn_rsqf(tot * (1.0f / 512.0f) + 1e-6f);
-        bf16* op = an + (size_t)(rowq + ql) * 512 + h * 64 + 4 * hi;
+        const f32x4 sq = *(const f32x4*)(ssq2p + ((size_t)hi * NT + rowq + ql) * 4);
+        float ts = (sq[0] + sq[1]) + (sq[2] + sq[3]); ts += __shfl_xor(ts, 32);
+        const float rstd = __builtin_amdgcn_rsqf(tot * (1.0f / 512.0f) + 1e-6f) * __builtin_amdgcn_sqrtf(ts * (1.0f / 512.0f) + 1e-6f);
+        bf16* op = an + (size_t)(rowq + ql) * 1024 + h * 64 + 4 * hi;
 #pragma unroll
         for (int g4 = 0; g4 < 4; ++g4) {
             u32x2 w0, w1;
@@ -600,15 +656,15 @@
     int tid_ = threadIdx.x; asm volatile("" : "+v"(tid_));
     const int tid = tid_, lane = tid & 63, wave = __builtin_amdgcn_readfirstlane(tid >> 6);
     LAS unsigned* XS = (LAS unsigned*)(lds + 16384 + wave * (32 * XS_STRIDE * 4));
-    const bf16* proj = (const bf16*)(a.ws + WS_PROJ);
-    const f32x2* AB = (const f32x2*)(a.ws + WS_ABAR); f32x2* SE = (f32x2*)(a.ws + WS_SEGE);
+    const bf16* proj = (const bf16*)(WSPTR() + WS_PROJ);
+    const f32x2* AB = (const f32x2*)(WSPTR() + WS_ABAR); f32x2* SE = (f32x2*)(WSPTR() + WS_SEGE);
     const int gw = blockIdx.x * NWAVES + wave, NGW = G * NWAVES;
     for (int wt = gw; wt < 4096; wt += NGW) {
         const int dir = wt & 1, seg = (wt >> 1) & 7, g = (wt >> 4) & 31, b = wt >> 9;
         const int cb = (layer * 2 + dir) * 32 + g;
         const f32x2 ab = AB[cb * 64 + lane];
         float sr = 0.f, si = 0.f;
-        const bf16x8* BBp = (const bf16x8*)(a.ws + WS_BB) + (size_t)cb * 4 * 64;
+        const bf16x8* BBp = (const bf16x8*)(WSPTR() + WS_BB) + (size_t)cb * 4 * 64;
         const int rowbase = b * SEQ + seg * 512;
         if (dir) ssm_pass<true, 0>(proj, rowbase, g, BBp, nullptr, ab[0], ab[1], sr, si, XS, lane, nullptr, nullptr, nullptr);
         else     ssm_pass<false, 0>(proj, rowbase, g, BBp, nullptr, ab[0], ab[1], sr, si, XS, lane, nullptr, nullptr, nullptr);
@@ -619,21 +675,21 @@
     int tid_ = threadIdx.x; asm volatile("" : "+v"(tid_));
     const int tid = tid_, lane = tid & 63, wave = __builtin_amdgcn_readfirstlane(tid >> 6);
     LAS unsigned* XS = (LAS unsigned*)(lds + 16384 + wave * (32 * XS_STRIDE * 4));
-    const bf16* proj = (const bf16*)(a.ws + WS_PROJ); bf16* zbuf = (bf16*)(a.ws + WS_Z);
-    const f32x2* AB = (const f32x2*)(a.ws + WS_ABAR); const f32x2* AP = (const f32x2*)(a.ws + WS_APOW); const f32x2* SE = (const f32x2*)(a.ws + WS_SEGE);
+    const bf16* proj = (const bf16*)(WSPTR() + WS_PROJ); bf16* zbuf = (bf16*)(WSPTR() + WS_Z);
+    const f32x2* AB = (const f32x2*)(WSPTR() + WS_ABAR); const f32x2* AP = (const f32x2*)(WSPTR() + WS_APOW); const f32x2* SE = (const f32x2*)(WSPTR() + WS_SEGE);
     const int gw = blockIdx.x * NWAVES + wave, NGW = G * NWAVES;
     (void)gw; (void)NGW;
     for (int wg = blockIdx.x; wg < 256; wg += G) {
         const int wt = wg * 8 + wave, g = (wg & 3) * 8 + wave, seg = (wg >> 2) & 7, b = wg >> 5;
         const int rowbase = b * SEQ + seg * 512;
-        f32x4* ysc = (f32x4*)(a.ws + WS_YSCR) + (size_t)wt * (16 * 2 * 64);
+        f32x4* ysc = (f32x4*)(WSPTR() + WS_YSCR) + (size_t)wt * (16 * 2 * 64);
         {
             const int cb = (layer * 2 + 1) * 32 + g;
             const f32x2 ab = AB[cb * 64 + lane], ap = AP[cb * 64 + lane];
             const f32x2* se = SE + ((size_t)((b * 32 + g) * 2 + 1) * 8) * 64 + lane;
             float sr = 0.f, si = 0.f;
             for (int k = 7; k > seg && !DIAG_NOCARRY; --k) { const f32x2 e = se[k * 64]; const float nr = ap[0] * sr - ap[1] * si + e[0], ni = ap[0] * si + ap[1] * sr + e[1]; sr = nr; si = ni; }
-            ssm_pass<true, 1>(proj, rowbase, g, (const bf16x8*)(a.ws + WS_BB) + (size_t)cb * 256, (const bf16x8*)(a.ws + WS_CC) + (size_t)cb * 256, ab[0], ab[1], sr, si, XS, lane, ysc, nullptr, nullptr);
+            ssm_pass<true, 1>(proj, rowbase, g, (const bf16x8*)(WSPTR() + WS_BB) + (size_t)cb * 256, (const bf16x8*)(WSPTR() + WS_CC) + (size_t)cb * 256, ab[0], ab[1], sr, si, XS, lane, ysc, nullptr, nullptr);
         }
         {
             const int cb = (layer * 2 + 0) * 32 + g;
@@ -641,7 +697,7 @@
             const f32x2* se = SE + ((size_t)((b * 32 + g) * 2 + 0) * 8) * 64 + lane;
             float sr = 0.f, si = 0.f;
             for (int k = 0; k < seg && !DIAG_NOCARRY; ++k) { const f32x2 e = se[k * 64]; const float nr = ap[0] * sr - ap[1] * si + e[0], ni = ap[0] * si + ap[1] * sr + e[1]; sr = nr; si = ni; }
-            ssm_pass<false, 2>(proj, rowbase, g, (const bf16x8*)(a.ws + WS_BB) + (size_t)cb * 256, (const bf16x8*)(a.ws + WS_CC) + (size_t)cb * 256, ab[0], ab[1], sr, si, XS, lane, ysc, a.in[16] + layer * 512, zbuf);
+            ssm_pass<false, 2>(proj, rowbase, g, (const bf16x8*)(WSPTR() + WS_BB) + (size_t)cb * 256, (const bf16x8*)(WSPTR() + WS_CC) + (size_t)cb * 256, ab[0], ab[1], sr, si, XS, lane, ysc, INP(16) + layer * 512, zbuf);
         }
     }
 }
@@ -650,14 +706,14 @@
     int tid_ = threadIdx.x; asm volatile("" : "+v"(tid_));
     const int tid = tid_, lane = tid & 63, wave = __builtin_amdgcn_readfirstlane(tid >> 6);
     const int gw = blockIdx.x * NWAVES + wave, NGW = G * NWAVES;
-    const float* ssq = (const float*)(a.ws + WS_SSQ); const f32x4* gn = (const f32x4*)a.in[26] + lane;
+    const float* ssq = (const float*)(WSPTR() + WS_SSQ); const f32x4* gn = (const f32x4*)INP(26) + lane;
     f32x4 gv[4];
 #pragma unroll
     for (int j = 0; j < 4; ++j) gv[j] = gn[64 * j];
     for (int m = gw; m < NT; m += NGW) {
         float s = (lane < 16) ? ssq[((size_t)(lane >> 2) * NT + m) * 4 + (lane & 3)] : 0.f; s = wave_sum(s);
         const float rs = __builtin_amdgcn_rsqf(s * (1.0f / 1024.0f) + 1e-6f);
-        f32x4* orow = (f32x4*)(a.out + (size_t)m * DM) + lane;
+        f32x4* orow = (f32x4*)(OUTPTR() + (size_t)m * DM) + lane;
 #pragma unroll
         for (int j = 0; j < 4; ++j) { const f32x4 v = orow[64 * j]; orow[64 * j] = v * rs * gv[j]; }
     }
@@ -731,7 +787,7 @@
     __syncthreads();
 }
 
-#define GRID_SYNC() xcd_barrier(xbar)
+#define GRID_SYNC() do { XcdBarrier xb_; xb_.bar = (unsigned*)(WSPTR() + WS_CTL); xb_.x = xb_xcc_id(); xb_.st = (volatile LAS unsigned*)((LAS unsigned char*)lds_raw + (LDS_BYTES - 64)); xcd_barrier(xb_); } while (0)
 __global__ void __launch_bounds__(NTHREADS, 2) hymba_fwd(Args a) {
     extern __shared__ __attribute__((aligned(16))) unsigned char lds_raw[];
     LAS unsigned char* lds = (LAS unsigned char*)lds_raw;
@@ -740,13 +796,18 @@
     volatile LAS unsigned* misc = (volatile LAS unsigned*)(lds + LDS_BYTES - 64);
     if (threadIdx.x < 16) misc[threadIdx.x] = 0u;
     __syncthreads();
-    const XcdBarrier xbar = xcd_barrier_post((unsigned*)(a.ws + WS_CTL), misc);
+    (void)xcd_barrier_post((unsigned*)(WSPTR() + WS_CTL), misc);
     grid.sync();
-    unsigned char* ws = a.ws;
-    float* xf = a.out; pg8::bf16_t* xb = (pg8::bf16_t*)(ws + WS_XB);
-    float* ssq = (float*)(ws + WS_SSQ); float* ssq2 = (float*)(ws + WS_SSQ2);
-    pg8::bf16_t* Hb = (pg8::bf16_t*)(ws + WS_H); pg8::bf16_t* projb = (pg8::bf16_t*)(ws + WS_PROJ); pg8::bf16_t* vTb = (pg8::bf16_t*)(ws + WS_VT);
-    pg8::bf16_t* anb = (pg8::bf16_t*)(ws + WS_AN); pg8::bf16_t* zb = (pg8::bf16_t*)(ws + WS_Z); pg8::bf16_t* sb = (pg8::bf16_t*)(ws + WS_S);
+#define ws WSPTR()
+#define xf OUTPTR()
+#define xb ((pg8::bf16_t*)(WSPTR() + WS_XB))
+#define ssq ((float*)(WSPTR() + WS_SSQ))
+#define ssq2 ((float*)(WSPTR() + WS_SSQ2))
+#define Hb ((pg8::bf16_t*)(WSPTR() + WS_H))
+#define projb ((pg8::bf16_t*)(WSPTR() + WS_PROJ))
+#define vTb ((pg8::bf16_t*)(WSPTR() + WS_VT))
+#define mixb ((pg8::bf16_t*)(WSPTR() + WS_MIX))
+#define zb ((pg8::bf16_t*)(WSPTR() + WS_Z))
 
     prologue(a, lds, G);
     GRID_SYNC();
@@ -771,28 +832,22 @@
                 pg8::gemm_phase<pg8::EpiProj, pg8::StaticOrder, true, true>(lds, g, S, E);
                 GRID_SYNC();
             }
-            for (int rep = 0; rep < 1 + DUP_MIX; ++rep) {
-            if (DUP_MIX != 3) attn_phase(a, lds, layer, G);
-            if (DUP_MIX != 2) ssm_p1(a, lds, layer, G);
+            for (int rep = 0; rep < N_P1; ++rep) ssm_p1(a, lds, layer, G);
             GRID_SYNC();
-            if (DUP_MIX != 2) ssm_p3(a, lds, layer, G);
+            for (int rep = 0; rep < N_P3; ++rep) ssm_p3(a, lds, layer, G);
             GRID_SYNC();
-            }
-            if (DIAG_MIXER != 2) {
+            {
                 pg8::Gemm g{zb, (const pg8::bf16_t*)(wl + W_GLU), NT, 512, 512}; pg8::StaticOrder S; S.init(NT, 512, G, bid);
-                pg8::EpiGlu E{zb, sb, a.in[18] + layer * 512, ssq2};
+                pg8::EpiGlu E{zb, mixb, INP(18) + layer * 512, ssq2};
                 pg8::gemm_phase<pg8::EpiGlu, pg8::StaticOrder, true, true>(lds, g, S, E);
                 GRID_SYNC();
             }
+            for (int rep = 0; rep < N_ATT; ++rep) attn_phase(a, lds, layer, G);
+            GRID_SYNC();
             {
-                pg8::Gemm g{anb, (const pg8::bf16_t*)(wl + W_OA), NT, DM, 512}; pg8::StaticOrder S; S.init(NT, DM, G, bid);
-                if (DIAG_MIXER == 1) { pg8::EpiResid<false, false> E{xf, xb, ssq, nullptr, 1.0f};
-                pg8::gemm_phase<pg8::EpiResid<false, false>, pg8::StaticOrder, true, true>(lds, g, S, E); }
-                if (DIAG_MIXER == 2) { pg8::EpiResid<false, true> E{xf, xb, ssq, nullptr, 1.0f};
-                pg8::gemm_phase<pg8::EpiResid<false, true>, pg8::StaticOrder, true, true>(lds, g, S, E); }
-                if (DIAG_MIXER != 2) { pg8::Gemm g2{sb, (const pg8::bf16_t*)(wl + W_OS), NT, DM, 512};
-                pg8::EpiResid<true, true> E2{xf, xb, ssq, ssq2, 1.0f};
-                pg8::gemm_phase<pg8::EpiResid<true, true>, pg8::StaticOrder, true, true>(lds, g2, S, E2); }
+                pg8::Gemm g{mixb, (const pg8::bf16_t*)(wl + W_OA), NT, DM, 1024}; pg8::StaticOrder S; S.init(NT, DM, G, bid);
+                pg8::EpiResid<true, true> E{xf, xb, ssq, ssq2, 1.0f};
+                pg8::gemm_phase<pg8::EpiResid<true, true>, pg8::StaticOrder, true, true>(lds, g, S, E);
                 GRID_SYNC();
             }
         }
@@ -800,6 +855,16 @@
     final_norm(a, G);
 }
 
+#undef ws
+#undef xf
+#undef xb
+#undef ssq
+#undef ssq2
+#undef Hb
+#undef projb
+#undef vTb
+#undef mixb
+#undef zb
 extern "C" void kernel_launch(void* const* d_in, const int* in_sizes, int n_in, void* d_out, int out_size, void* d_ws, size_t ws_size, hipStream_t stream) {
     static int grid = 0;
     if (grid == 0) {
```
